# Kernel optimization log

Hardware: AMD Instinct MI355X
Metric: run time of the kernel (lower is better)

## Reference

```python
"""Hybrid streaming encoder trunk: one inference step for two request groups that share weights.

Per layer (DEPTH layers):
  h = RMSNorm(x) * (1 + scale1(c)) + shift1(c)
  z = h @ w_in + b_in, one combined projection whose columns are split between the mLSTM branch,
      the HGRN2 branch and the two per-channel merge gates
  mLSTM branch (8 heads x 256): causal depthwise conv (width 4) + SiLU on q/k columns, exponential
      input gate, sigmoid forget gate, running-max stabiliser, chunkwise-parallel matrix memory,
      per-head RMSNorm, sigmoid output gate, projection to D_MODEL
  HGRN2 branch (16 heads, key/forget dim 128, value dim 128): forget gate with layer-wise lower bound,
      key = 1 - forget, chunkwise gated linear recurrence, per-head RMSNorm, sigmoid output gate,
      projection to D_MODEL
  merged = sigmoid(gA) * branchA + sigmoid(gB) * branchB ; x += gate1(c) * (merged @ w_o)
  h = RMSNorm(x) * (1 + scale2(c)) + shift2(c) ; x += gate2(c) * (relu(h @ w_up)^2 @ w_down)
Final RMSNorm.

All recurrences are exact per-frame causal recurrences; chunks of CHUNK frames are only a blocking
device, so a frame reads itself and earlier frames (which is within the chunk-causal reach).

Inputs:
  x_prompt (BATCH, SEQ, D_MODEL)          first SEQ frames of BATCH new streams (positions 0..SEQ-1)
  x_sample (DEC_BATCH, DEC_SEQ, D_MODEL)  next frames of DEC_BATCH running streams (positions PAST_LEN..)
  cache_conv    (DEPTH, DEC_BATCH, CONV_W-1, 2*MA_WIDTH)   last pre-conv mLSTM q/k rows
  state_mlstm_C (DEPTH, DEC_BATCH, MA_HEADS, MA_HEAD_DIM, MA_HEAD_DIM)  stabilised matrix memory
  state_mlstm_n (DEPTH, DEC_BATCH, MA_HEADS, MA_HEAD_DIM)  stabilised normaliser
  state_mlstm_m (DEPTH, DEC_BATCH, MA_HEADS)               running-max stabiliser
  state_hgrn    (DEPTH, DEC_BATCH, HB_HEADS, HB_KEY_DIM, HB_VAL_DIM)  HGRN2 expanded state
  c_prompt (BATCH, D_MODEL), c_sample (DEC_BATCH, D_MODEL)  conditioning vectors
  weights with leading DEPTH axis (final_g is (D_MODEL,))
Returns the tuple
  (y_prompt (BATCH, SEQ, D_MODEL), y_sample (DEC_BATCH, DEC_SEQ, D_MODEL),
   conv_p (DEPTH, BATCH, CONV_W-1, 2*MA_WIDTH), C_p (DEPTH, BATCH, MA_HEADS, MA_HEAD_DIM, MA_HEAD_DIM),
   n_p (DEPTH, BATCH, MA_HEADS, MA_HEAD_DIM), m_p (DEPTH, BATCH, MA_HEADS),
   S_p (DEPTH, BATCH, HB_HEADS, HB_KEY_DIM, HB_VAL_DIM),
   conv_s, C_s, n_s, m_s, S_s  (same layouts with DEC_BATCH))
"""
import jax, jax.numpy as jnp
from jax import lax
import numpy as np

D_MODEL = 2048
BATCH = 4
SEQ = 4096
DEPTH = 4
DEC_BATCH = 8
DEC_SEQ = 16

CHUNK = 64
MA_HEADS = 8
MA_HEAD_DIM = 256
MA_WIDTH = MA_HEADS * MA_HEAD_DIM
CONV_W = 4
HB_HEADS = 16
HB_KEY_DIM = 128
HB_VAL_DIM = 128
HB_WIDTH = HB_HEADS * HB_KEY_DIM
HB_VWIDTH = HB_HEADS * HB_VAL_DIM
D_FF = 4 * D_MODEL
N_IN = 4 * MA_WIDTH + 2 * HB_WIDTH + 2 * HB_VWIDTH + 2 * D_MODEL + 2 * MA_HEADS
EPS = 1e-6
NEG = -1e30


def rmsnorm(x, g):
    xf = x.astype(jnp.float32)
    y = xf * lax.rsqrt(jnp.mean(xf * xf, axis=-1, keepdims=True) + EPS)
    return (y * g.astype(jnp.float32)).astype(x.dtype)


def head_rmsnorm(h, g):
    y = h * lax.rsqrt(jnp.mean(h * h, axis=-1, keepdims=True) + EPS)
    return y.reshape(h.shape[:2] + (-1,)) * g.astype(jnp.float32)


def to_chunks(a, L):
    B, T = a.shape[:2]
    return jnp.swapaxes(a.reshape((B, T // L, L) + a.shape[2:]), 0, 1)


def from_chunks(a):
    a = jnp.swapaxes(a, 0, 1)
    return a.reshape((a.shape[0], a.shape[1] * a.shape[2]) + a.shape[3:])


def causal_dwconv(buf, u, w, b):
    full = jnp.concatenate([buf.astype(jnp.float32), u], axis=1)
    T = u.shape[1]
    wf = w.astype(jnp.float32)
    y = b.astype(jnp.float32) + full[:, 0:T] * wf[0]
    for j in range(1, CONV_W):
        y = y + full[:, j:j + T] * wf[j]
    return y, full[:, -(CONV_W - 1):]


def mlstm_step(carry, inp):
    c_mat, n_vec, m_run = carry
    q, k, v, ig, lf = inp
    L = q.shape[1]
    mask = jnp.tril(jnp.ones((L, L), dtype=bool))
    b = jnp.swapaxes(jnp.cumsum(lf, axis=1), 1, 2)
    igt = jnp.swapaxes(ig, 1, 2)
    log_d = jnp.where(mask, b[..., :, None] - b[..., None, :] + igt[..., None, :], NEG)
    log_inter = b + m_run[..., None]
    m_t = jnp.maximum(log_inter, jnp.max(log_d, axis=-1))
    d = jnp.exp(log_d - m_t[..., None])
    w_inter = jnp.exp(log_inter - m_t)
    s = jnp.einsum('blhd,bshd->bhls', q, k) * d
    num = (jnp.einsum('bhls,bshv->blhv', s, v)
           + jnp.swapaxes(w_inter, 1, 2)[..., None] * jnp.einsum('blhd,bhdv->blhv', q, c_mat))
    qn = jnp.sum(s, axis=-1) + w_inter * jnp.einsum('blhd,bhd->bhl', q, n_vec)
    denom = jnp.maximum(jnp.abs(qn), jnp.exp(-m_t))
    h = num / jnp.swapaxes(denom, 1, 2)[..., None]
    w_last = jnp.swapaxes(d[..., -1, :], 1, 2)[..., None]
    decay = w_inter[..., -1]
    c_new = decay[..., None, None] * c_mat + jnp.einsum('bshd,bshv->bhdv', k * w_last, v)
    n_new = decay[..., None] * n_vec + jnp.sum(k * w_last, axis=1)
    return (c_new, n_new, m_t[..., -1]), h


def mlstm_scan(q, k, v, ig, lf, c0, n0, m0):
    L = min(CHUNK, q.shape[1])
    xs = (to_chunks(q, L), to_chunks(k, L), to_chunks(v, L), to_chunks(ig, L), to_chunks(lf, L))
    init = (c0.astype(jnp.float32), n0.astype(jnp.float32), m0.astype(jnp.float32))
    (c1, n1, m1), h = lax.scan(mlstm_step, init, xs)
    return from_chunks(h), c1, n1, m1


def hgrn_step(s_mat, inp):
    q, k, v, lf = inp
    L = q.shape[1]
    mask = jnp.tril(jnp.ones((L, L), dtype=bool))[:, :, None, None]
    b = jnp.cumsum(lf, axis=1)
    decay = jnp.exp(jnp.where(mask, b[:, :, None] - b[:, None, :], NEG))
    a = jnp.einsum('btshd,bshd->bhts', decay * q[:, :, None], k)
    o = jnp.einsum('bhts,bshv->bthv', a, v) + jnp.einsum('bthd,bhdv->bthv', q * jnp.exp(b), s_mat)
    b_last = b[:, -1]
    s_new = (jnp.exp(b_last)[..., None] * s_mat
             + jnp.einsum('bshd,bshv->bhdv', k * jnp.exp(b_last[:, None] - b), v))
    return s_new, o


def hgrn_scan(q, k, v, lf, s0):
    L = min(CHUNK, q.shape[1])
    xs = (to_chunks(q, L), to_chunks(k, L), to_chunks(v, L), to_chunks(lf, L))
    s1, o = lax.scan(hgrn_step, s0.astype(jnp.float32), xs)
    return from_chunks(o), s1


def mixer_block(h, conv_buf, c0, n0, m0, s0, lb, w_in, b_in, conv_w, conv_b,
                ma_norm, hb_norm, w_br_a, w_br_b, w_o):
    B, T, _ = h.shape
    dt = h.dtype
    z = (h @ w_in + b_in).astype(jnp.float32)
    cuts = [int(i) for i in np.cumsum([2 * MA_WIDTH, MA_WIDTH, MA_WIDTH, HB_WIDTH, HB_WIDTH,
                                      HB_VWIDTH, HB_VWIDTH, D_MODEL, D_MODEL, MA_HEADS])]
    qk_a, v_a, o_a, q_b, f_b, i_b, og_b, g_a, g_b, ig_a, fg_a = jnp.split(z, cuts, axis=-1)
    qk_a, new_buf = causal_dwconv(conv_buf, qk_a, conv_w, conv_b)
    q_a, k_a = jnp.split(jax.nn.silu(qk_a), 2, axis=-1)
    q_a = q_a.reshape(B, T, MA_HEADS, MA_HEAD_DIM)
    k_a = k_a.reshape(B, T, MA_HEADS, MA_HEAD_DIM) * (MA_HEAD_DIM ** -0.5)
    v_a = v_a.reshape(B, T, MA_HEADS, MA_HEAD_DIM)
    h_a, c1, n1, m1 = mlstm_scan(q_a, k_a, v_a, ig_a, jax.nn.log_sigmoid(fg_a), c0, n0, m0)
    y_a = head_rmsnorm(h_a, ma_norm) * jax.nn.sigmoid(o_a)
    lb = lb.astype(jnp.float32)
    f_gate = lb + (1.0 - lb) * jax.nn.sigmoid(f_b)
    log_f = jnp.log(f_gate)
    k_b = (1.0 - lb) * jax.nn.sigmoid(-f_b)
    q_b = jax.nn.silu(q_b)
    hshape = (B, T, HB_HEADS, HB_KEY_DIM)
    h_b, s1 = hgrn_scan(q_b.reshape(hshape), k_b.reshape(hshape),
                        i_b.reshape(B, T, HB_HEADS, HB_VAL_DIM), log_f.reshape(hshape), s0)
    y_b = head_rmsnorm(h_b, hb_norm) * jax.nn.sigmoid(og_b)
    merged = (jax.nn.sigmoid(g_a) * (y_a.astype(dt) @ w_br_a)
              + jax.nn.sigmoid(g_b) * (y_b.astype(dt) @ w_br_b))
    out = merged.astype(dt) @ w_o
    return out, new_buf, c1, n1, m1, s1


def trunk(x, c, conv_c, st_c, st_n, st_m, st_s, lb_all, ada_w, ada_b, norm1_g, norm2_g,
          w_in, b_in, conv_w, conv_b, ma_norm, hb_norm, w_br_a, w_br_b, w_o, w_up, w_down, final_g):
    cs = jax.nn.silu(c)
    bufs, cms, nvs, mrs, sms = [], [], [], [], []
    for l in range(DEPTH):
        mod = (cs @ ada_w[l] + ada_b[l])[:, None, :]
        sh1, sc1, g1, sh2, sc2, g2 = jnp.split(mod, 6, axis=-1)
        h = rmsnorm(x, norm1_g[l]) * (1 + sc1) + sh1
        out, buf, c1, n1, m1, s1 = mixer_block(h, conv_c[l], st_c[l], st_n[l], st_m[l], st_s[l], lb_all[l],
                                               w_in[l], b_in[l], conv_w[l], conv_b[l], ma_norm[l], hb_norm[l],
                                               w_br_a[l], w_br_b[l], w_o[l])
        x = x + (g1 * out).astype(x.dtype)
        h = rmsnorm(x, norm2_g[l]) * (1 + sc2) + sh2
        u = jnp.square(jax.nn.relu(h @ w_up[l]))
        x = x + (g2 * (u @ w_down[l])).astype(x.dtype)
        bufs.append(buf); cms.append(c1); nvs.append(n1); mrs.append(m1); sms.append(s1)
    y = rmsnorm(x, final_g)
    return y, jnp.stack(bufs), jnp.stack(cms), jnp.stack(nvs), jnp.stack(mrs), jnp.stack(sms)


def setup_inputs(seed: int = 0) -> dict:
    key = jax.random.key(seed)
    ks = jax.random.split(key, 32)
    f32 = jnp.float32

    def nrm(k, shape, s):
        return jax.random.normal(k, shape, f32) * s

    D = D_MODEL
    b_in = nrm(ks[13], (DEPTH, N_IN), 0.02)
    fg_off = jax.random.uniform(ks[14], (DEPTH, MA_HEADS), f32, minval=3.0, maxval=6.0)
    b_in = b_in.at[:, N_IN - MA_HEADS:].add(fg_off)
    return {
        'x_prompt': nrm(ks[0], (BATCH, SEQ, D), 1.0),
        'x_sample': nrm(ks[1], (DEC_BATCH, DEC_SEQ, D), 1.0),
        'cache_conv': nrm(ks[2], (DEPTH, DEC_BATCH, CONV_W - 1, 2 * MA_WIDTH), 1.0),
        'state_mlstm_C': nrm(ks[3], (DEPTH, DEC_BATCH, MA_HEADS, MA_HEAD_DIM, MA_HEAD_DIM), 0.1),
        'state_mlstm_n': nrm(ks[4], (DEPTH, DEC_BATCH, MA_HEADS, MA_HEAD_DIM), 0.1),
        'state_mlstm_m': nrm(ks[5], (DEPTH, DEC_BATCH, MA_HEADS), 1.0),
        'state_hgrn': nrm(ks[6], (DEPTH, DEC_BATCH, HB_HEADS, HB_KEY_DIM, HB_VAL_DIM), 0.3),
        'c_prompt': nrm(ks[7], (BATCH, D), 1.0),
        'c_sample': nrm(ks[8], (DEC_BATCH, D), 1.0),
        'ada_w': nrm(ks[9], (DEPTH, D, 6 * D), 0.5 * D ** -0.5),
        'ada_b': nrm(ks[10], (DEPTH, 6 * D), 0.02),
        'norm1_g': 1.0 + nrm(ks[11], (DEPTH, D), 0.02),
        'norm2_g': 1.0 + nrm(ks[12], (DEPTH, D), 0.02),
        'w_in': nrm(ks[15], (DEPTH, D, N_IN), D ** -0.5),
        'b_in': b_in,
        'conv_w': nrm(ks[16], (DEPTH, CONV_W, 2 * MA_WIDTH), 0.5),
        'conv_b': nrm(ks[17], (DEPTH, 2 * MA_WIDTH), 0.02),
        'ma_norm': 1.0 + nrm(ks[18], (DEPTH, MA_WIDTH), 0.02),
        'hgrn_lb_raw': nrm(ks[19], (DEPTH, HB_WIDTH), 1.0),
        'hb_norm': 1.0 + nrm(ks[20], (DEPTH, HB_VWIDTH), 0.02),
        'w_br_a': nrm(ks[21], (DEPTH, MA_WIDTH, D), MA_WIDTH ** -0.5),
        'w_br_b': nrm(ks[22], (DEPTH, HB_VWIDTH, D), HB_VWIDTH ** -0.5),
        'w_o': nrm(ks[23], (DEPTH, D, D), D ** -0.5),
        'w_up': nrm(ks[24], (DEPTH, D, D_FF), D ** -0.5),
        'w_down': nrm(ks[25], (DEPTH, D_FF, D), D_FF ** -0.5),
        'final_g': 1.0 + nrm(ks[26], (D,), 0.02),
    }


def reference(x_prompt, x_sample, cache_conv, state_mlstm_C, state_mlstm_n, state_mlstm_m, state_hgrn,
              c_prompt, c_sample, ada_w, ada_b, norm1_g, norm2_g, w_in, b_in, conv_w, conv_b, ma_norm,
              hgrn_lb_raw, hb_norm, w_br_a, w_br_b, w_o, w_up, w_down, final_g):
    lb_sm = jax.nn.softmax(hgrn_lb_raw.astype(jnp.float32), axis=0)
    lb_all = jnp.cumsum(lb_sm, axis=0) - lb_sm[0]
    weights = (ada_w, ada_b, norm1_g, norm2_g, w_in, b_in, conv_w, conv_b, ma_norm, hb_norm,
               w_br_a, w_br_b, w_o, w_up, w_down, final_g)
    bp = x_prompt.shape[0]
    f32 = jnp.float32
    z_conv = jnp.zeros((DEPTH, bp, CONV_W - 1, 2 * MA_WIDTH), f32)
    z_c = jnp.zeros((DEPTH, bp, MA_HEADS, MA_HEAD_DIM, MA_HEAD_DIM), f32)
    z_n = jnp.zeros((DEPTH, bp, MA_HEADS, MA_HEAD_DIM), f32)
    z_m = jnp.zeros((DEPTH, bp, MA_HEADS), f32)
    z_s = jnp.zeros((DEPTH, bp, HB_HEADS, HB_KEY_DIM, HB_VAL_DIM), f32)
    y_prompt, conv_p, c_p, n_p, m_p, s_p = trunk(x_prompt, c_prompt, z_conv, z_c, z_n, z_m, z_s,
                                                 lb_all, *weights)
    y_sample, conv_s, c_s, n_s, m_s, s_s = trunk(x_sample, c_sample, cache_conv, state_mlstm_C,
                                                 state_mlstm_n, state_mlstm_m, state_hgrn,
                                                 lb_all, *weights)
    return (y_prompt, y_sample, conv_p, c_p, n_p, m_p, s_p, conv_s, c_s, n_s, m_s, s_s)
```

## Files before the change

### kernel.hip

```cpp
#include <hip/hip_runtime.h>
#include <cstdio>
#include <cstdint>
#ifndef MK_PER_PHASE
#define MK_PER_PHASE 0
#endif
namespace pg8 {
#define PG8_LAS __attribute__((address_space(3)))
typedef unsigned short bf16_t;
typedef short bf16x8 __attribute__((ext_vector_type(8)));
typedef float f32x4 __attribute__((ext_vector_type(4)));
typedef unsigned u32x4 __attribute__((ext_vector_type(4)));
constexpr int BM = 256, BK = 64, HALF = 128, HTB = HALF * BK * 2  , STAGE_BYTES = 8 * HTB, NXCD = 8, WGM = 8;

__host__ __device__ __forceinline__ int lds_byte(int r, int c) { const int st = (r >> 4) * 2 + (c >> 5), rr = r & 15, cc = c & 31, ob = rr * 64 + cc * 2; return st * 1024 + (ob ^ (((ob >> 9) & 1) << 5)); }
__host__ __device__ __forceinline__ void stage_rc(int b, int& R, int& C) { const int st = b / 1024, sb = b % 1024, swz = sb ^ (((sb >> 9) & 1) << 5); R = (st >> 1) * 16 + swz / 64; C = (st & 1) * 32 + (swz % 64) / 2; }
__host__ __device__ __forceinline__ int perm32(int rho) { const int n = rho >> 4, i = rho & 15; return 8 * (i >> 2) + 4 * n + (i & 3); }

struct Unit { int pm, pn, k0, nt, half; };
struct Gemm { const bf16_t* A; const bf16_t* Bt; int M, N, K; };

struct StaticOrder {
    int nM, nN, nwg, G, c;
    __host__ __device__ void init(int M, int N, int G_, int c_) { nM = M / BM; nN = N / BM; nwg = nM * nN; G = G_; c = c_; }
    __host__ __device__ __forceinline__ bool next(int i, Unit& u) const {
        const long L = (long)i * G + c; if (L >= nwg) return false;
        int wgid = (int)L; { const int q = nwg / NXCD, r = nwg % NXCD, xcd = wgid % NXCD, off = wgid / NXCD; wgid = (xcd < r ? xcd * (q + 1) : r * (q + 1) + (xcd - r) * q) + off; }
        const int nig = WGM * nN, gid = wgid / nig, fm = gid * WGM, gsz = (nM - fm) < WGM ? (nM - fm) : WGM;
        u.pm = fm + ((wgid % nig) % gsz); u.pn = (wgid % nig) / gsz; return true;
    }
    __device__ __forceinline__ void a_ready(const Unit&) const {}
    __device__ __forceinline__ void done(const Unit&) const {}
};

struct SplitOrder {
    int nM, nN, nwg, G, c, S, ntK, wgm;
    __device__ __forceinline__ void init(int Mfull, int N, int K, int S_, int G_, int c_, int wgm_ = WGM) { nM = Mfull / BM; nN = N / BM; nwg = nM * nN; G = G_; c = c_; S = S_; ntK = K / BK; wgm = wgm_; }
    __device__ __forceinline__ bool next(int i, Unit& u) const {
        const long L = (long)i * G + c; const bool full = L < nwg; const int j = full ? 0 : (int)(L - nwg);
        if (!full && j >= nN * S) return false;
        int wgid = full ? (int)L : 0; { const int q = nwg / NXCD, r = nwg % NXCD, xcd = wgid % NXCD, off = wgid / NXCD; wgid = (xcd < r ? xcd * (q + 1) : r * (q + 1) + (xcd - r) * q) + off; }
        const int nig = wgm * nN, gid = wgid / nig, fm = gid * wgm, gsz = (nM - fm) < wgm ? (nM - fm) : wgm;
        const int pm_f = fm + ((wgid % nig) % gsz), pn_f = (wgid % nig) / gsz;
        const int nts = ntK / S;
        const int pm = full ? pm_f : nM, pn = full ? pn_f : (j % nN), k0 = full ? 0 : (j / nN) * nts, nt = full ? ntK : nts, half = full ? 0 : 1;
        u = Unit{pm, pn, k0, nt, half}; return true;
    }
    __device__ __forceinline__ void a_ready(const Unit&) const {}
    __device__ __forceinline__ void done(const Unit&) const {}
};

__device__ __forceinline__ unsigned cvt_pk_bf16(float lo, float hi) { unsigned r; asm volatile("v_cvt_pk_bf16_f32 %0, %1, %2" : "=v"(r) : "v"(lo), "v"(hi)); return r; }
typedef float f32x2 __attribute__((ext_vector_type(2)));
template <class Epi, class Sched, bool ALIGN_EPI = false, bool SP2 = false>
__device__ __forceinline__ void gemm_phase(PG8_LAS unsigned char* lds, const Gemm g, const Sched& S, const Epi& E) {
    int tid_ = threadIdx.x; asm volatile("" : "+v"(tid_));
    const int tid = tid_, wid = __builtin_amdgcn_readfirstlane(tid >> 6), lane = tid & 63, wr = wid >> 2, wc = wid & 3, fr = lane & 15, fq = lane >> 4;
    const int K = g.K;
    unsigned voffA[2], voffB[2];
#pragma unroll
    for (int i = 0; i < 2; ++i) { int R, C; stage_rc(tid * 16 + i * 8192, R, C); const int Rb = Epi::PERM ? ((R & ~31) + perm32(R & 31)) : R;
        voffA[i] = (unsigned)(R * K + C) * 2u; voffB[i] = (unsigned)(Rb * K + C) * 2u; }
    const size_t kstep = (size_t)(BK * 2);
    const size_t hstep = (size_t)HALF * K * 2;
    const size_t tstep = 2 * hstep;
    const unsigned ldsw = (unsigned)wid * 1024u;
    const int aoff = lds_byte(wr * 64 + fr, fq * 8), boff = lds_byte(wc * 32 + fr, fq * 8);
#define PG8_SA(b, h) (((b) * 2 + (h)) * HTB)
#define PG8_SB(b, h) ((4 + (b) * 2 + (h)) * HTB)
#define PG8_STAGE(bufoff, gbase, voff) do { _Pragma("unroll") for (int _i = 0; _i < 2; ++_i) \
        __builtin_amdgcn_global_load_lds((const unsigned*)((const char*)(gbase) + (voff)[_i]), (PG8_LAS unsigned*)(lds + (bufoff) + ldsw + _i * 8192), 16, 0, 0); } while (0)
#define PG8_LDA(dst, b, h) do { _Pragma("unroll") for (int m = 0; m < 4; ++m) _Pragma("unroll") for (int k = 0; k < 2; ++k) dst[m][k] = *(const PG8_LAS bf16x8*)(lds + PG8_SA(b, h) + aoff + m * 2048 + k * 1024); } while (0)
#define PG8_LDB(dst, b, h) do { _Pragma("unroll") for (int n = 0; n < 2; ++n) _Pragma("unroll") for (int k = 0; k < 2; ++k) dst[n][k] = *(const PG8_LAS bf16x8*)(lds + PG8_SB(b, h) + boff + n * 2048 + k * 1024); } while (0)
#define PG8_MMA(ai, bj, At, Bt) do { __builtin_amdgcn_s_setprio(1); _Pragma("unroll") for (int m = 0; m < 4; ++m) _Pragma("unroll") for (int n = 0; n < 2; ++n) _Pragma("unroll") for (int k = 0; k < 2; ++k) \
        acc[ai][bj][m][n] = __builtin_amdgcn_mfma_f32_16x16x32_bf16(Bt[n][k], At[m][k], acc[ai][bj][m][n], 0, 0, 0); __builtin_amdgcn_s_setprio(0); } while (0)
#define PG8_WAIT_V(n) asm volatile("s_waitcnt vmcnt(" #n ")" ::: "memory")
#define PG8_WAIT_L(n) asm volatile("s_waitcnt lgkmcnt(" #n ")" ::: "memory")
#define PG8_BAR __builtin_amdgcn_s_barrier()
#define PG8_SCHED __builtin_amdgcn_sched_barrier(0)
    Unit cur, nxt; int ui = 0;
    if (!S.next(0, cur)) return;
    f32x4 acc[2][2][4][2];
#pragma unroll
    for (int a = 0; a < 2; ++a)
#pragma unroll
        for (int b = 0; b < 2; ++b)
#pragma unroll
            for (int m = 0; m < 4; ++m)
#pragma unroll
                for (int n = 0; n < 2; ++n) acc[a][b][m][n] = (f32x4){0.f, 0.f, 0.f, 0.f};
    bf16x8 At[4][2], B0[2][2], B1[2][2];
    const char* cA = (const char*)g.A + (size_t)cur.pm * tstep + (size_t)cur.k0 * kstep; const char* cB = (const char*)g.Bt + (size_t)cur.pn * tstep + (size_t)cur.k0 * kstep;
    S.a_ready(cur);
    if constexpr (SP2) {
        PG8_STAGE(PG8_SB(0, 0), cB, voffB); PG8_STAGE(PG8_SB(0, 1), cB + hstep, voffB); PG8_STAGE(PG8_SA(0, 0), cA, voffA); PG8_STAGE(PG8_SA(0, 1), cA + hstep, voffA);
        if (wr == 1) PG8_BAR;
        PG8_WAIT_V(2); PG8_BAR;
        PG8_STAGE(PG8_SB(1, 0), cB + kstep, voffB); PG8_STAGE(PG8_SA(1, 0), cA + kstep, voffA); PG8_STAGE(PG8_SB(1, 1), cB + hstep + kstep, voffB);
        PG8_WAIT_V(6); PG8_BAR;
    } else {
        PG8_STAGE(PG8_SB(0, 0), cB, voffB); PG8_STAGE(PG8_SA(0, 0), cA, voffA); PG8_STAGE(PG8_SB(0, 1), cB + hstep, voffB); PG8_STAGE(PG8_SA(0, 1), cA + hstep, voffA);
        if (wr == 1) PG8_BAR;
        PG8_WAIT_V(4); PG8_BAR;
        PG8_STAGE(PG8_SB(1, 0), cB + kstep, voffB); PG8_STAGE(PG8_SA(1, 0), cA + kstep, voffA); PG8_STAGE(PG8_SB(1, 1), cB + hstep + kstep, voffB);
        PG8_WAIT_V(6); PG8_BAR;
    }
    for (;;) {
        const bool has_next = S.next(ui + 1, nxt);
        const char* nA = has_next ? (const char*)g.A + (size_t)nxt.pm * tstep + (size_t)nxt.k0 * kstep : cA; const char* nB = has_next ? (const char*)g.Bt + (size_t)nxt.pn * tstep + (size_t)nxt.k0 * kstep : cB;
        const int nt = cur.nt; const bool fullrows = (cur.half == 0);
#ifdef PROBE_KTWICE
        _Pragma("nounroll") for (int pass_ = 0; pass_ < 2; ++pass_) { const char* nA_ = pass_ == 0 ? cA : nA; const char* nB_ = pass_ == 0 ? cB : nB;
#else
        { const char* nA_ = nA; const char* nB_ = nB;
#endif
        for (int t = 0; t < nt; t += 2) {
            const bool last = (t == nt - 2);
            const char* a1 = cA + (size_t)(t + 1) * kstep;
            const char* a2 = last ? nA_ : cA + (size_t)(t + 2) * kstep; const char* b2 = last ? nB_ : cB + (size_t)(t + 2) * kstep;
            const char* a3 = a2 + kstep; const char* b3 = b2 + kstep;
            if (last && has_next) S.a_ready(nxt);
            if constexpr (SP2) {
            PG8_LDB(B0, 0, 0); PG8_LDB(B1, 0, 1); PG8_SCHED; PG8_LDA(At, 0, 0); PG8_STAGE(PG8_SA(1, 1), a1 + hstep, voffA);
            PG8_WAIT_V(8); PG8_WAIT_L(0); PG8_BAR; PG8_MMA(0, 0, At, B0); PG8_MMA(0, 1, At, B1); PG8_BAR; PG8_SCHED;
            PG8_LDA(At, 0, 1); PG8_STAGE(PG8_SB(0, 0), b2, voffB); PG8_STAGE(PG8_SB(0, 1), b2 + hstep, voffB); PG8_STAGE(PG8_SA(0, 0), a2, voffA);
            PG8_WAIT_V(8); PG8_WAIT_L(0); PG8_BAR; if (fullrows) { PG8_MMA(1, 0, At, B0); PG8_MMA(1, 1, At, B1); } PG8_BAR; PG8_SCHED;
            PG8_LDB(B0, 1, 0); PG8_LDB(B1, 1, 1); PG8_SCHED; PG8_LDA(At, 1, 0); PG8_STAGE(PG8_SA(0, 1), a2 + hstep, voffA);
            PG8_WAIT_V(8); PG8_WAIT_L(0); PG8_BAR; PG8_MMA(0, 0, At, B0); PG8_MMA(0, 1, At, B1); PG8_BAR; PG8_SCHED;
            PG8_LDA(At, 1, 1); PG8_STAGE(PG8_SB(1, 0), b3, voffB); PG8_STAGE(PG8_SB(1, 1), b3 + hstep, voffB); PG8_STAGE(PG8_SA(1, 0), a3, voffA);
            PG8_WAIT_V(8); PG8_WAIT_L(0); PG8_BAR; if (fullrows) { PG8_MMA(1, 0, At, B0); PG8_MMA(1, 1, At, B1); } PG8_BAR; PG8_SCHED;
            } else {
            PG8_LDB(B0, 0, 0); PG8_SCHED; PG8_LDA(At, 0, 0); PG8_STAGE(PG8_SA(1, 1), a1 + hstep, voffA);
            PG8_WAIT_L(8); PG8_BAR; PG8_WAIT_L(0); PG8_MMA(0, 0, At, B0); PG8_BAR; PG8_SCHED;
            PG8_LDB(B1, 0, 1); PG8_STAGE(PG8_SB(0, 0), b2, voffB);
            PG8_BAR; PG8_WAIT_L(0); PG8_MMA(0, 1, At, B1); PG8_BAR;
            PG8_LDA(At, 0, 1); PG8_STAGE(PG8_SA(0, 0), a2, voffA);
            PG8_BAR; PG8_WAIT_L(0); if (fullrows) PG8_MMA(1, 0, At, B0); PG8_BAR; PG8_SCHED;
            PG8_STAGE(PG8_SB(0, 1), b2 + hstep, voffB);
            PG8_WAIT_V(6); PG8_BAR; if (fullrows) PG8_MMA(1, 1, At, B1); PG8_BAR;
            PG8_LDB(B0, 1, 0); PG8_SCHED; PG8_LDA(At, 1, 0); PG8_STAGE(PG8_SA(0, 1), a2 + hstep, voffA);
            PG8_WAIT_L(8); PG8_BAR; PG8_WAIT_L(0); PG8_MMA(0, 0, At, B0); PG8_BAR; PG8_SCHED;
            PG8_LDB(B1, 1, 1); PG8_STAGE(PG8_SB(1, 0), b3, voffB);
            PG8_BAR; PG8_WAIT_L(0); PG8_MMA(0, 1, At, B1); PG8_BAR;
            PG8_LDA(At, 1, 1); PG8_STAGE(PG8_SA(1, 0), a3, voffA);
            PG8_BAR; PG8_WAIT_L(0); if (fullrows) PG8_MMA(1, 0, At, B0); PG8_BAR; PG8_SCHED;
            PG8_STAGE(PG8_SB(1, 1), b3 + hstep, voffB);
            PG8_WAIT_V(6); PG8_BAR; if (fullrows) PG8_MMA(1, 1, At, B1); PG8_BAR;
            }
        }
        }
#ifdef PROBE_KTWICE
        _Pragma("unroll") for (int a_ = 0; a_ < 2; ++a_) _Pragma("unroll") for (int b_ = 0; b_ < 2; ++b_) _Pragma("unroll") for (int m_ = 0; m_ < 4; ++m_) _Pragma("unroll") for (int n_ = 0; n_ < 2; ++n_) acc[a_][b_][m_][n_] = acc[a_][b_][m_][n_] * 0.5f;
#endif
        if constexpr (ALIGN_EPI) { if (wr == 0) PG8_BAR; }
        if constexpr (!Epi::AFTER_DRAIN) { E(acc, cur, wr, wc, fr, fq);
#ifdef PROBE_EPI_TWICE
            if constexpr (Epi::IDEMPOTENT) { asm volatile("" ::: "memory"); E(acc, cur, wr, wc, fr, fq); }
#endif
            S.done(cur); }
        if (!has_next) break;
#pragma unroll
        for (int a = 0; a < 2; ++a)
#pragma unroll
            for (int b = 0; b < 2; ++b)
#pragma unroll
                for (int m = 0; m < 4; ++m)
#pragma unroll
                    for (int n = 0; n < 2; ++n) acc[a][b][m][n] = (f32x4){0.f, 0.f, 0.f, 0.f};
        cur = nxt; cA = nA; cB = nB; ++ui;
        if constexpr (ALIGN_EPI) { if (wr == 1) PG8_BAR; }
    }
    PG8_WAIT_V(0);
    if constexpr (!ALIGN_EPI) { if (wr == 0) PG8_BAR; }
    PG8_BAR;
    if constexpr (Epi::AFTER_DRAIN) { E.fused(acc, cur, wr, wc, fr, fq, lds, wid, lane); S.done(cur); }
#undef PG8_SA
#undef PG8_SB
#undef PG8_STAGE
#undef PG8_LDA
#undef PG8_LDB
#undef PG8_MMA
#undef PG8_WAIT_V
#undef PG8_WAIT_L
#undef PG8_BAR
#undef PG8_SCHED
}
}

constexpr int D = 2048, NB = 4, SEQ = 4096, DEPTH = 4, NSB = 8, SSEQ = 16;
constexpr int MPR = NB * SEQ;
constexpr int MS = NSB * SSEQ;
constexpr int M = MPR + MS;
constexpr int MP = 16640;
constexpr int NIN = 20496, NINP = 20736;
constexpr int DFF = 8192;
constexpr int ZQK = 0, ZVA = 4096, ZOA = 6144, ZQB = 8192, ZFB = 10240, ZIB = 12288, ZOGB = 14336, ZGA = 16384, ZGB = 18432, ZGT = 20480;
constexpr int MODW = 6 * D;
constexpr float EPS = 1e-6f;
constexpr int NCHUNKS = NB * (SEQ / 64) + NSB;

__device__ __forceinline__ int row_batch(int r) { int b = r < MPR ? (r >> 12) : 4 + ((r - MPR) >> 4); return b > 11 ? 11 : b; }
__device__ __forceinline__ float bf2f(unsigned short b) { return __uint_as_float(((unsigned)b) << 16); }
__device__ __forceinline__ float sigm(float x) { return __builtin_amdgcn_rcpf(1.0f + __expf(-x)); }

namespace pg8 {
__device__ __forceinline__ void unpack8(const u32x4 w, float (&f)[8]) {
    f[0] = __uint_as_float(w.x << 16); f[1] = __uint_as_float(w.x & 0xffff0000u); f[2] = __uint_as_float(w.y << 16); f[3] = __uint_as_float(w.y & 0xffff0000u);
    f[4] = __uint_as_float(w.z << 16); f[5] = __uint_as_float(w.z & 0xffff0000u); f[6] = __uint_as_float(w.w << 16); f[7] = __uint_as_float(w.w & 0xffff0000u);
}
struct EpiZ {
    static constexpr bool PERM = true, AFTER_DRAIN = false, IDEMPOTENT = true;
    bf16_t* Z; const float* bias; float* G;
    __device__ __forceinline__ void operator()(const f32x4 (&acc)[2][2][4][2], const Unit& u, int wr, int wc, int fr, int fq) const {
        const int row0 = u.pm * BM + wr * 64 + fr, col0 = u.pn * BM + wc * 32 + 8 * fq;
        const bool gates = (u.pn == 80) && (wc == 0) && (fq < 2);
        const f32x4 bb[2][2] = {{*(const f32x4*)(bias + col0), *(const f32x4*)(bias + col0 + 4)}, {*(const f32x4*)(bias + col0 + HALF), *(const f32x4*)(bias + col0 + HALF + 4)}};
#pragma unroll
        for (int bj = 0; bj < 2; ++bj) {
            const f32x4 b0 = bb[bj][0], b1 = bb[bj][1];
#pragma unroll
            for (int ai = 0; ai < 2; ++ai)
#pragma unroll
                for (int m = 0; m < 4; ++m) { const int row = row0 + ai * HALF + m * 16; bf16_t* rowp = Z + (size_t)row * NINP + col0;
                    const f32x4 v0 = acc[ai][bj][m][0] + b0, v1 = acc[ai][bj][m][1] + b1;
                    u32x4 w; w.x = cvt_pk_bf16(v0[0], v0[1]); w.y = cvt_pk_bf16(v0[2], v0[3]); w.z = cvt_pk_bf16(v1[0], v1[1]); w.w = cvt_pk_bf16(v1[2], v1[3]);
                    *(u32x4*)(rowp + bj * HALF) = w;
                    if (bj == 0 && gates) { float* gp = G + (size_t)row * 16 + 8 * fq; *(f32x4*)gp = v0; *(f32x4*)(gp + 4) = v1; } }
        }
    }
};
struct EpiGateTmp {
    static constexpr bool PERM = true, AFTER_DRAIN = false, IDEMPOTENT = false;
    const bf16_t* Zg; float* T;
    __device__ __forceinline__ void operator()(const f32x4 (&acc)[2][2][4][2], const Unit& u, int wr, int wc, int fr, int fq) const {
        const int row0 = u.pm * BM + wr * 64 + fr, col0 = u.pn * BM + wc * 32 + 8 * fq;
#pragma unroll
        for (int ai = 0; ai < 2; ++ai) {
            u32x4 gz[4][2];
#pragma unroll
            for (int m = 0; m < 4; ++m)
#pragma unroll
                for (int bj = 0; bj < 2; ++bj) gz[m][bj] = *(const u32x4*)(Zg + (size_t)(row0 + ai * HALF + m * 16) * NINP + col0 + bj * HALF);
#pragma unroll
            for (int m = 0; m < 4; ++m) { const int row = row0 + ai * HALF + m * 16;
#pragma unroll
                for (int bj = 0; bj < 2; ++bj) { const int c = col0 + bj * HALF; float gf[8]; unpack8(gz[m][bj], gf);
                    f32x4 v0 = acc[ai][bj][m][0], v1 = acc[ai][bj][m][1];
#pragma unroll
                    for (int j = 0; j < 4; ++j) { v0[j] *= sigm(gf[j]); v1[j] *= sigm(gf[4 + j]); }
                    float* tp = T + (size_t)row * D + c; *(f32x4*)tp = v0; *(f32x4*)(tp + 4) = v1; } }
            asm volatile("" ::: "memory");
        }
    }
};
struct EpiMerge {
    static constexpr bool PERM = true, AFTER_DRAIN = false, IDEMPOTENT = false;
    const bf16_t* Zg; const float* T; bf16_t* O;
    __device__ __forceinline__ void operator()(const f32x4 (&acc)[2][2][4][2], const Unit& u, int wr, int wc, int fr, int fq) const {
        const int row0 = u.pm * BM + wr * 64 + fr, col0 = u.pn * BM + wc * 32 + 8 * fq;
#pragma unroll
        for (int ai = 0; ai < 2; ++ai)
#pragma unroll
            for (int mp = 0; mp < 2; ++mp) {
                u32x4 gz[2][2]; f32x4 t0[2][2], t1[2][2];
#pragma unroll
                for (int mm = 0; mm < 2; ++mm)
#pragma unroll
                    for (int bj = 0; bj < 2; ++bj) { const int row = row0 + ai * HALF + (2 * mp + mm) * 16, c = col0 + bj * HALF; gz[mm][bj] = *(const u32x4*)(Zg + (size_t)row * NINP + c);
                        const float* tp = T + (size_t)row * D + c; t0[mm][bj] = *(const f32x4*)tp; t1[mm][bj] = *(const f32x4*)(tp + 4); }
#pragma unroll
                for (int mm = 0; mm < 2; ++mm)
#pragma unroll
                    for (int bj = 0; bj < 2; ++bj) { const int m = 2 * mp + mm, row = row0 + ai * HALF + m * 16, c = col0 + bj * HALF; float gf[8]; unpack8(gz[mm][bj], gf);
                        f32x4 v0 = t0[mm][bj], v1 = t1[mm][bj];
#pragma unroll
                        for (int j = 0; j < 4; ++j) { v0[j] += acc[ai][bj][m][0][j] * sigm(gf[j]); v1[j] += acc[ai][bj][m][1][j] * sigm(gf[4 + j]); }
                        u32x4 w; w.x = cvt_pk_bf16(v0[0], v0[1]); w.y = cvt_pk_bf16(v0[2], v0[3]); w.z = cvt_pk_bf16(v1[0], v1[1]); w.w = cvt_pk_bf16(v1[2], v1[3]);
                        *(u32x4*)(O + (size_t)row * D + c) = w; }
                asm volatile("" ::: "memory");
            }
    }
};
struct EpiResid {
    static constexpr bool PERM = false, AFTER_DRAIN = false, IDEMPOTENT = false;
    float* X; const float* gate; const float* Xsrc;
    __device__ __forceinline__ void operator()(const f32x4 (&acc)[2][2][4][2], const Unit& u, int wr, int wc, int fr, int fq) const {
        const int row0 = u.pm * BM + wr * 64 + fr, col0 = u.pn * BM + wc * 32 + 4 * fq;
        if (!u.half) {
            const float* gp = gate + (size_t)row_batch(u.pm * BM) * MODW + col0;
            const f32x4 gv[2][2] = {{*(const f32x4*)gp, *(const f32x4*)(gp + 16)}, {*(const f32x4*)(gp + HALF), *(const f32x4*)(gp + HALF + 16)}};
#pragma unroll
            for (int ai = 0; ai < 2; ++ai) {
                f32x4 xv[4][2][2];
#pragma unroll
                for (int m = 0; m < 4; ++m)
#pragma unroll
                    for (int bj = 0; bj < 2; ++bj)
#pragma unroll
                        for (int n = 0; n < 2; ++n) xv[m][bj][n] = *(const f32x4*)(Xsrc + (size_t)(row0 + ai * HALF + m * 16) * D + col0 + bj * HALF + n * 16);
#pragma unroll
                for (int m = 0; m < 4; ++m)
#pragma unroll
                    for (int bj = 0; bj < 2; ++bj)
#pragma unroll
                        for (int n = 0; n < 2; ++n) *(f32x4*)(X + (size_t)(row0 + ai * HALF + m * 16) * D + col0 + bj * HALF + n * 16) = xv[m][bj][n] + gv[bj][n] * acc[ai][bj][m][n];
                asm volatile("" ::: "memory");
            }
        } else {
#pragma unroll
            for (int m = 0; m < 4; ++m) { const int row = row0 + m * 16; const float* gp = gate + (size_t)row_batch(row) * MODW + col0; float* xp = X + (size_t)row * D + col0;
#pragma unroll
                for (int bj = 0; bj < 2; ++bj)
#pragma unroll
                    for (int n = 0; n < 2; ++n) { const int o = bj * HALF + n * 16; const f32x4 d = *(const f32x4*)(gp + o) * acc[0][bj][m][n];
#pragma unroll
                        for (int e = 0; e < 4; ++e) __hip_atomic_fetch_add(xp + o + e, d[e], __ATOMIC_RELAXED, __HIP_MEMORY_SCOPE_AGENT); } }
        }
    }
};
struct EpiRelu2 {
    static constexpr bool PERM = true, AFTER_DRAIN = false, IDEMPOTENT = true;
    bf16_t* O; int ldc;
    __device__ __forceinline__ void operator()(const f32x4 (&acc)[2][2][4][2], const Unit& u, int wr, int wc, int fr, int fq) const {
        const int row0 = u.pm * BM + wr * 64 + fr, col0 = u.pn * BM + wc * 32 + 8 * fq;
#pragma unroll
        for (int ai = 0; ai < 2; ++ai)
#pragma unroll
            for (int m = 0; m < 4; ++m) { bf16_t* rowp = O + (size_t)(row0 + ai * HALF + m * 16) * ldc + col0;
#pragma unroll
                for (int bj = 0; bj < 2; ++bj) { f32x4 v0 = acc[ai][bj][m][0], v1 = acc[ai][bj][m][1];
#pragma unroll
                    for (int j = 0; j < 4; ++j) { const float a = fmaxf(v0[j], 0.f), b = fmaxf(v1[j], 0.f); v0[j] = a * a; v1[j] = b * b; }
                    u32x4 w; w.x = cvt_pk_bf16(v0[0], v0[1]); w.y = cvt_pk_bf16(v0[2], v0[3]); w.z = cvt_pk_bf16(v1[0], v1[1]); w.w = cvt_pk_bf16(v1[2], v1[3]);
                    *(u32x4*)(rowp + bj * HALF) = w; } }
    }
};
}

constexpr size_t MiB = 1u << 20;
constexpr size_t WS_CTL = 0, CTL_ZERO_BYTES = 1 * MiB;
constexpr size_t WS_MOD = 1 * MiB;
constexpr size_t WS_LB = 4 * MiB;
constexpr size_t WS_BIN = 4 * MiB + 65536;
constexpr size_t WS_E1 = 5 * MiB, WS_E2 = 8 * MiB;
constexpr size_t WS_G = 11 * MiB;
constexpr size_t WS_W = 16 * MiB;
constexpr size_t W_WIN = 0, W_WBA = 81 * MiB, W_WBB = 89 * MiB, W_WO = 97 * MiB, W_WUP = 105 * MiB, W_WDN = 137 * MiB, W_LAYER = 169 * MiB;
constexpr size_t WS_X = 692 * MiB;
constexpr size_t WS_H = 822 * MiB;
constexpr size_t WS_Z = 887 * MiB;
constexpr size_t WS_QA = 1546 * MiB;
constexpr size_t WS_KA = 1611 * MiB;
constexpr size_t WS_QB = 1676 * MiB;
constexpr size_t WS_KB = 1741 * MiB;
constexpr size_t WS_HA = 1806 * MiB;
constexpr size_t WS_HB = 1936 * MiB;
constexpr size_t WS_GP = 2066 * MiB;
constexpr size_t WS_END = 2072 * MiB;
static_assert((size_t)NINP * D * 2 <= 81 * MiB && (size_t)MP * NINP * 2 <= (WS_QA - WS_Z) && (size_t)MP * D * 2 == 65 * MiB && WS_W + 4 * W_LAYER <= WS_X, "ws map");
constexpr int CW_BAR = 4096;

constexpr size_t O_YP = 0, O_YS = O_YP + (size_t)MPR * D, O_CONVP = O_YS + (size_t)MS * D, O_CP = O_CONVP + (size_t)DEPTH * NB * 3 * 4096,
    O_NP = O_CP + (size_t)DEPTH * NB * 8 * 65536, O_MP = O_NP + (size_t)DEPTH * NB * 8 * 256, O_SP = O_MP + (size_t)DEPTH * NB * 8,
    O_CONVS = O_SP + (size_t)DEPTH * NB * 16 * 16384, O_CS = O_CONVS + (size_t)DEPTH * NSB * 3 * 4096, O_NS = O_CS + (size_t)DEPTH * NSB * 8 * 65536,
    O_MS = O_NS + (size_t)DEPTH * NSB * 8 * 256, O_SS = O_MS + (size_t)DEPTH * NSB * 8, O_END = O_SS + (size_t)DEPTH * NSB * 16 * 16384;

constexpr int RING_OFF = 0, RING_BYTES = 131072;
constexpr int LDS_BYTES = 155648;
constexpr int MISC_OFF = LDS_BYTES - 256;
constexpr int SC_Q = 0, SC_K = 33792, SC_VT = 67584, SC_VW = 79104, SC_CT = 90624, SC_P = 132864, SC_H = 142080, SC_END = 151296;
constexpr int LQB = 528;
constexpr int LVB = 144;
constexpr int HS_Q = 0, HS_K = 17408, HS_VT = 34816, HS_ST = 44032, HS_P = 61440, HS_H = 70656;
constexpr int LHB = 272;
static_assert(SC_END <= MISC_OFF, "LDS map");

#define GAS __attribute__((address_space(1)))
#define LAS __attribute__((address_space(3)))
#define DI __device__ __forceinline__
typedef unsigned short bf16;
typedef float f32x4 __attribute__((ext_vector_type(4)));
typedef unsigned u32x2 __attribute__((ext_vector_type(2)));
typedef unsigned u32x4 __attribute__((ext_vector_type(4)));
typedef short bf16x8 __attribute__((ext_vector_type(8)));
typedef GAS unsigned gu32;
#define RLX_AGENT __ATOMIC_RELAXED, __HIP_MEMORY_SCOPE_AGENT
#define LDS_WAIT() asm volatile("s_waitcnt lgkmcnt(0)" ::: "memory")
#define VM_WAIT() asm volatile("s_waitcnt vmcnt(0)" ::: "memory")
DI unsigned f2bf(float f) { unsigned u = __float_as_uint(f); return (u + 0x7fffu + ((u >> 16) & 1u)) >> 16; }
DI unsigned pk2(float lo, float hi) { return f2bf(lo) | (f2bf(hi) << 16); }
DI float wave_sum(float v) {
#pragma unroll
    for (int o = 1; o < 64; o <<= 1) v += __shfl_xor(v, o);
    return v;
}
DI unsigned cvtpk(float lo, float hi) { unsigned r; asm volatile("v_cvt_pk_bf16_f32 %0, %1, %2" : "=v"(r) : "v"(lo), "v"(hi)); return r; }
DI float logsig(float x) { return fminf(x, 0.f) - __logf(1.0f + __expf(-fabsf(x))); }
#define XB_TMO      128
#define XB_XCNT(j)  (256  + 64 * (j))
#define XB_XSUB(j)  (1280 + 64 * (j))
#define XB_XGEN(j)  (2304 + 64 * (j))
#define XB_TOP      3328
#define XB_TOPGEN   3392
#define XCD_BAR_WORDS 3456
#define XB_SPIN_CAP (1u << 18)

__device__ __forceinline__ unsigned xb_ld(unsigned* p)              { return __hip_atomic_load(p, __ATOMIC_RELAXED, __HIP_MEMORY_SCOPE_AGENT); }
__device__ __forceinline__ unsigned xb_add(unsigned* p, unsigned v) { return __hip_atomic_fetch_add(p, v, __ATOMIC_RELAXED, __HIP_MEMORY_SCOPE_AGENT); }
__device__ __forceinline__ unsigned xb_xcc_id() { return (unsigned)__builtin_amdgcn_s_getreg((3 << 11) | 20) & 0xFu; }
#define XB_SPIN(cond, bar) do { unsigned _sp = 0; while (cond) { __builtin_amdgcn_s_sleep(1); \
    if ((++_sp & 255u) == 0u) { if (xb_ld(&(bar)[XB_TMO])) break; if (_sp > XB_SPIN_CAP) { atomicAdd(&(bar)[XB_TMO], 1u); break; } } } } while (0)

__device__ __forceinline__ bool xb_tid0() { int t = threadIdx.x; asm volatile("" : "+v"(t)); return t == 0; }
struct XcdBarrier {
    unsigned* bar; unsigned x;
    volatile LAS unsigned* st;
};

__device__ __forceinline__ XcdBarrier xcd_barrier_post(unsigned* bar, volatile LAS unsigned* st) {
    XcdBarrier b; b.bar = bar; b.x = xb_xcc_id(); b.st = st;
    if (xb_tid0()) (void)xb_add(&bar[XB_XCNT(b.x)], 1u);
    return b;
}
__device__ __forceinline__ void xcd_barrier_complete(unsigned* bar, unsigned x, unsigned& nloc, unsigned& nx) {
    const unsigned G = gridDim.x * gridDim.y * gridDim.z;
    unsigned sum, cnt, mine, sp = 0u;
    for (;;) {
        sum = 0u; cnt = 0u; mine = 0u;
#pragma unroll
        for (unsigned j = 0; j < 16; ++j) { const unsigned c = xb_ld(&bar[XB_XCNT(j)]); sum += c; cnt += (c > 0u) ? 1u : 0u; mine = (j == x) ? c : mine; }
        if (sum == G) break;
        __builtin_amdgcn_s_sleep(1);
        if ((++sp & 255u) == 0u) { if (xb_ld(&bar[XB_TMO])) break; if (sp > XB_SPIN_CAP) { atomicAdd(&bar[XB_TMO], 1u); break; } }
    }
    nloc = mine > 0u ? mine : 1u; nx = cnt > 0u ? cnt : 1u;
}

__device__ __forceinline__ void xcd_barrier(const XcdBarrier& b) {
    asm volatile("s_waitcnt vmcnt(0)" ::: "memory");
    __syncthreads();
    if (xb_tid0()) {
        unsigned* bar = b.bar;
        __builtin_amdgcn_s_waitcnt(0);
        unsigned nloc = b.st[0], nx = b.st[1];
        if (nloc == 0u) { xcd_barrier_complete(bar, b.x, nloc, nx); b.st[0] = nloc; b.st[1] = nx; }
        const unsigned old = xb_add(&bar[XB_XSUB(b.x)], 1u);
        const unsigned gen = old / nloc;
        if (old + 1u == (gen + 1u) * nloc) {
            __builtin_amdgcn_fence(__ATOMIC_RELEASE, "agent");
            asm volatile("s_waitcnt vmcnt(0)" ::: "memory");
            const unsigned og = xb_add(&bar[XB_TOP], 1u);
            const unsigned tg = og / nx;
            if (og + 1u == (tg + 1u) * nx) xb_add(&bar[XB_TOPGEN], 1u);
            else XB_SPIN(xb_ld(&bar[XB_TOPGEN]) == tg, bar);
            __builtin_amdgcn_fence(__ATOMIC_ACQUIRE, "agent");
            xb_add(&bar[XB_XGEN(b.x)], 1u);
            asm volatile("s_waitcnt vmcnt(0)" ::: "memory");
        } else {
            XB_SPIN(xb_ld(&bar[XB_XGEN(b.x)]) == gen, bar);
            __builtin_amdgcn_fence(__ATOMIC_ACQUIRE, "agent");
            asm volatile("s_waitcnt vmcnt(0)" ::: "memory");
        }
    }
    __syncthreads();
}

struct Ctx { LAS unsigned char* lds; unsigned char* ws; const float* const* in; float* out; int tid, lane, wave, G, bid; };

struct TItem { const float* W; bf16* WT; int K, Nsrc, k0, n0; };
DI void p0_item_decode(const Ctx& F, int it, TItem& t) {
    constexpr int I0 = 32 * (NINP / 64), I1 = 32 * 32, I4 = 32 * 128, I5 = 128 * 32, IL = I0 + 3 * I1 + I4 + I5;
    const int l = it / IL; int r = it % IL; unsigned char* wl = F.ws + WS_W + (size_t)l * W_LAYER; const float* const* in = F.in;
    const float* W; bf16* WT; int K, Nsrc, Npad;
    if (r < I0) { W = in[13] + (size_t)l * D * NIN; WT = (bf16*)(wl + W_WIN); K = D; Nsrc = NIN; Npad = NINP; }
    else if ((r -= I0) < I1) { W = in[20] + (size_t)l * D * D; WT = (bf16*)(wl + W_WBA); K = D; Nsrc = D; Npad = D; }
    else if ((r -= I1) < I1) { W = in[21] + (size_t)l * D * D; WT = (bf16*)(wl + W_WBB); K = D; Nsrc = D; Npad = D; }
    else if ((r -= I1) < I1) { W = in[22] + (size_t)l * D * D; WT = (bf16*)(wl + W_WO); K = D; Nsrc = D; Npad = D; }
    else if ((r -= I1) < I4) { W = in[23] + (size_t)l * D * DFF; WT = (bf16*)(wl + W_WUP); K = D; Nsrc = DFF; Npad = DFF; }
    else { r -= I4; W = in[24] + (size_t)l * DFF * D; WT = (bf16*)(wl + W_WDN); K = DFF; Nsrc = D; Npad = D; }
    const int nblk = Npad / 64; t.W = W; t.WT = WT; t.K = K; t.Nsrc = Nsrc; t.k0 = 64 * (r / nblk); t.n0 = 64 * (r % nblk);
}
DI void p0_item_load(const TItem& t, int lane, f32x4 (&v)[16]) {
    const int nq = lane & 15, kr = lane >> 4, n = t.n0 + 4 * nq; const bool ok = n < t.Nsrc;
#pragma unroll
    for (int i = 0; i < 16; ++i) v[i] = ok ? *(const GAS f32x4*)(t.W + (size_t)(t.k0 + 4 * i + kr) * t.Nsrc + n) : (f32x4){0.f, 0.f, 0.f, 0.f};
}
DI void p0_item_store(const TItem& t, int lane, const f32x4 (&v)[16], LAS float* scr) {
    const int nq = lane & 15, kr = lane >> 4;
#pragma unroll
    for (int i = 0; i < 16; ++i) { LAS float* s = scr + (4 * i + kr) * 65 + 4 * nq; s[0] = v[i].x; s[1] = v[i].y; s[2] = v[i].z; s[3] = v[i].w; }
    LDS_WAIT(); asm volatile("" ::: "memory");
#pragma unroll
    for (int j = 0; j < 8; ++j) { const int pr = lane + 64 * j, nn = pr >> 3, c = pr & 7; const LAS float* s = scr + (8 * c) * 65 + nn;
        u32x4 o; o.x = cvtpk(s[0 * 65], s[1 * 65]); o.y = cvtpk(s[2 * 65], s[3 * 65]); o.z = cvtpk(s[4 * 65], s[5 * 65]); o.w = cvtpk(s[6 * 65], s[7 * 65]);
        *(GAS u32x4*)(t.WT + (size_t)(t.n0 + nn) * t.K + t.k0 + 8 * c) = o; }
    LDS_WAIT(); asm volatile("" ::: "memory");
}

DI void p0_prologue(const Ctx& F) {
    const float* const* in = F.in;
    const int gw = F.bid * 8 + F.wave, NGW = F.G * 8;
    const int gt = F.bid * 512 + F.tid, NGT = F.G * 512;
    {
        LAS float* csT = (LAS float*)F.lds;
        LAS float* red = (LAS float*)(F.lds + 98304);
        for (int i = F.tid; i < 12 * D; i += 512) { const int r = i / D, k = i % D; const float c = r < 4 ? in[7][r * D + k] : in[8][(r - 4) * D + k]; csT[k * 12 + r] = c * sigm(c); }
        __syncthreads();
        float* MOD = (float*)(F.ws + WS_MOD);
        for (int u = F.bid; u < DEPTH * (MODW / 256); u += F.G) {
            const int l = u / (MODW / 256), j0 = (u % (MODW / 256)) * 256;
            const float* wp = in[9] + (size_t)l * D * MODW + (size_t)(256 * F.wave) * MODW + j0 + 4 * F.lane;
            f32x4 acc[12];
#pragma unroll
            for (int r = 0; r < 12; ++r) acc[r] = (f32x4){0.f, 0.f, 0.f, 0.f};
#pragma unroll 8
            for (int k = 0; k < 256; ++k) { const f32x4 w = *(const GAS f32x4*)(wp + (size_t)k * MODW); const LAS f32x4* cp = (const LAS f32x4*)(csT + (256 * F.wave + k) * 12);
                const f32x4 c0 = cp[0], c1 = cp[1], c2 = cp[2];
                acc[0] += w * c0[0]; acc[1] += w * c0[1]; acc[2] += w * c0[2]; acc[3] += w * c0[3]; acc[4] += w * c1[0]; acc[5] += w * c1[1]; acc[6] += w * c1[2]; acc[7] += w * c1[3];
                acc[8] += w * c2[0]; acc[9] += w * c2[1]; acc[10] += w * c2[2]; acc[11] += w * c2[3]; }
#pragma unroll
            for (int hf = 0; hf < 2; ++hf) {
#pragma unroll
                for (int r = 0; r < 6; ++r) *(LAS f32x4*)(red + ((F.wave * 6 + r) * 256 + 4 * F.lane)) = acc[6 * hf + r];
                __syncthreads();
                for (int i = F.tid; i < 6 * 256; i += 512) { const int r = i / 256, c = i % 256; float s = 0.f;
#pragma unroll
                    for (int w = 0; w < 8; ++w) s += red[(w * 6 + r) * 256 + c];
                    MOD[((size_t)l * 12 + 6 * hf + r) * MODW + j0 + c] = s + in[10][(size_t)l * MODW + j0 + c]; }
                __syncthreads();
            }
        }
    }
    {
        LAS float* scr = (LAS float*)(F.lds + F.wave * 16640);
        constexpr int IL = 32 * (NINP / 64) + 3 * 32 * 32 + 32 * 128 + 128 * 32, NIT = DEPTH * IL;
        f32x4 va[16], vb[16]; TItem ta, tb;
        int it = gw;
        if (it < NIT) { p0_item_decode(F, it, ta); p0_item_load(ta, F.lane, va); }
        while (it < NIT) {
            const int itn = it + NGW;
            if (itn < NIT) { p0_item_decode(F, itn, tb); p0_item_load(tb, F.lane, vb); }
            p0_item_store(ta, F.lane, va, scr);
            it = itn; if (it >= NIT) break;
            const int itn2 = it + NGW;
            if (itn2 < NIT) { p0_item_decode(F, itn2, ta); p0_item_load(ta, F.lane, va); }
            p0_item_store(tb, F.lane, vb, scr);
            it = itn2;
        }
    }
    {
        f32x4* Xs = (f32x4*)(F.ws + WS_X) + (size_t)MPR * D / 4; const f32x4* xs = (const f32x4*)in[1];
        for (size_t i = gt; i < (size_t)MS * D / 4; i += NGT) Xs[i] = xs[i];
        const size_t pad0 = (size_t)M * D * 2 / 16, pad1 = (size_t)MP * D * 2 / 16;
        u32x4* h4 = (u32x4*)(F.ws + WS_H); u32x4* a4 = (u32x4*)(F.ws + WS_QA); u32x4* b4 = (u32x4*)(F.ws + WS_KA);
        for (size_t i = pad0 + gt; i < pad1; i += NGT) { const u32x4 z = {0u, 0u, 0u, 0u}; h4[i] = z; a4[i] = z; b4[i] = z; }
    }
    {
        float* LB = (float*)(F.ws + WS_LB);
        for (int d = gt; d < 2048; d += NGT) { float r[4], mx = -1e30f;
#pragma unroll
            for (int l = 0; l < 4; ++l) { r[l] = in[18][l * 2048 + d]; mx = fmaxf(mx, r[l]); }
            float e[4], s = 0.f;
#pragma unroll
            for (int l = 0; l < 4; ++l) { e[l] = __expf(r[l] - mx); s += e[l]; }
            const float inv = 1.0f / s; float cum = 0.f;
#pragma unroll
            for (int l = 0; l < 4; ++l) { if (l > 0) cum += e[l] * inv; LB[l * 2048 + d] = cum; } }
        float* BIN = (float*)(F.ws + WS_BIN);
        for (int i = gt; i < DEPTH * NINP; i += NGT) { const int l = i / NINP, c = i % NINP; BIN[i] = c < NIN ? in[14][(size_t)l * NIN + c] : 0.f; }
    }
}

DI void norm_phase(const Ctx& F, const float* gain, const float* modl  , int sh_off, int sc_off, const float* Xp  ) {
    const int gw = F.bid * 8 + F.wave, NGW = F.G * 8;
    const float* X = (const float*)(F.ws + WS_X); bf16* H = (bf16*)(F.ws + WS_H);
    for (int row = gw; row < M; row += NGW) {
        const GAS f32x4* xr = (const GAS f32x4*)((row < MPR ? Xp : X) + (size_t)row * D) + F.lane;
        f32x4 v[8]; float ss = 0.f;
#pragma unroll
        for (int j = 0; j < 8; ++j) { v[j] = xr[64 * j]; ss += (v[j].x * v[j].x + v[j].y * v[j].y) + (v[j].z * v[j].z + v[j].w * v[j].w); }
        const float rs = rsqrtf(wave_sum(ss) * (1.0f / D) + EPS);
        const float* mb = modl + (size_t)row_batch(row) * MODW;
        GAS u32x2* o8 = (GAS u32x2*)(H + (size_t)row * D) + F.lane;
#pragma unroll
        for (int j = 0; j < 8; ++j) { const int c = 4 * F.lane + 256 * j; const f32x4 g = *(const f32x4*)(gain + c), sc = *(const f32x4*)(mb + sc_off + c), sh = *(const f32x4*)(mb + sh_off + c);
            const f32x4 y = (v[j] * rs) * g * (sc + 1.0f) + sh; u32x2 w; w.x = pk2(y.x, y.y); w.y = pk2(y.z, y.w); o8[64 * j] = w; }
    }
}
DI void final_norm_phase(const Ctx& F) {
    const int gw = F.bid * 8 + F.wave, NGW = F.G * 8;
    const float* X = (const float*)(F.ws + WS_X); const float* gain = F.in[25];
    for (int row = gw; row < M; row += NGW) {
        const GAS f32x4* xr = (const GAS f32x4*)(X + (size_t)row * D) + F.lane;
        f32x4 v[8]; float ss = 0.f;
#pragma unroll
        for (int j = 0; j < 8; ++j) { v[j] = xr[64 * j]; ss += (v[j].x * v[j].x + v[j].y * v[j].y) + (v[j].z * v[j].z + v[j].w * v[j].w); }
        const float rs = rsqrtf(wave_sum(ss) * (1.0f / D) + EPS);
        GAS f32x4* o = (GAS f32x4*)(F.out + (size_t)row * D) + F.lane;
#pragma unroll
        for (int j = 0; j < 8; ++j) { const f32x4 g = *(const f32x4*)(gain + 4 * F.lane + 256 * j); o[64 * j] = (v[j] * rs) * g; }
    }
}

DI void prep_phase(const Ctx& F, int l) {
    const bf16* Z = (const bf16*)(F.ws + WS_Z);
    bf16* QA = (bf16*)(F.ws + WS_QA); bf16* KA = (bf16*)(F.ws + WS_KA); bf16* QB = (bf16*)(F.ws + WS_QB); bf16* KB = (bf16*)(F.ws + WS_KB);
    float* E1 = (float*)(F.ws + WS_E1); float* E2 = (float*)(F.ws + WS_E2);
    const float* LB = (const float*)(F.ws + WS_LB) + l * 2048;
    constexpr int NGC = 12, NCONV = M / 16, NHG = NCHUNKS * 8;
    const float* G = (const float*)(F.ws + WS_G); float* GP = (float*)(F.ws + WS_GP);
    const bool chainblk = F.bid < NGC && F.G > 2 * NGC;
    const int it_step = F.G > 2 * NGC ? (chainblk ? NGC + NCONV + NHG : F.G - NGC) : F.G;
    for (int it0 = F.bid; it0 < NGC + NCONV + NHG; it0 += it_step) {
        if (it0 < NGC) {
            const int chain = it0 * 8 + F.wave, lane = F.lane;
            const bool sample = chain >= 32; const int cc = sample ? chain - 32 : chain, b = cc >> 3, h = cc & 7;
            const int row0 = sample ? MPR + b * SSEQ : b * SEQ, nchunk = sample ? 1 : SEQ / 64, Tv = sample ? SSEQ : 64;
            float m_prev = sample ? F.in[5][((size_t)l * NSB + b) * 8 + h] : 0.f;
            for (int c = 0; c < nchunk; ++c) {
                const int r0 = row0 + 64 * c;
                const float igv = lane < Tv ? G[(size_t)(r0 + lane) * 16 + h] : -1e30f; const float lfv = lane < Tv ? logsig(G[(size_t)(r0 + lane) * 16 + 8 + h]) : 0.f;
                float bc = lfv;
#pragma unroll
                for (int o = 1; o < 64; o <<= 1) { const float y = __shfl_up(bc, o); if (lane >= o) bc += y; }
                float gm = igv - bc;
#pragma unroll
                for (int o = 1; o < 64; o <<= 1) { const float y = __shfl_up(gm, o); if (lane >= o) gm = fmaxf(gm, y); }
                const float mt = bc + fmaxf(gm, m_prev);
                const float winter = __expf(bc + m_prev - mt), enm = __expf(-mt);
                const float m_last = __shfl(mt, 63), b_last = __shfl(bc, 63);
                const float wlast = __expf(b_last - bc + igv - m_last);
                if (lane < Tv) { float* gp = GP + ((size_t)(r0 + lane) * 8 + h) * 8; *(f32x4*)gp = (f32x4){bc - mt, igv - bc, winter, enm}; *(f32x4*)(gp + 4) = (f32x4){wlast, mt, 0.f, 0.f}; }
                m_prev = m_last;
            }
            continue;
        }
        const int it = it0 - NGC;
        if (it < NCONV) {
            const int r0 = it * 16, c0 = 8 * F.tid; const bool sample = r0 >= MPR;
            const int t0 = sample ? 0 : (r0 & (SEQ - 1)); const int bs = sample ? (r0 - MPR) >> 4 : (r0 >> 12);
            float w[4][8], cb[8];
#pragma unroll
            for (int j = 0; j < 4; ++j) { const f32x4 a = *(const f32x4*)(F.in[15] + ((size_t)l * 4 + j) * 4096 + c0), b = *(const f32x4*)(F.in[15] + ((size_t)l * 4 + j) * 4096 + c0 + 4);
                w[j][0] = a.x; w[j][1] = a.y; w[j][2] = a.z; w[j][3] = a.w; w[j][4] = b.x; w[j][5] = b.y; w[j][6] = b.z; w[j][7] = b.w; }
            { const f32x4 a = *(const f32x4*)(F.in[16] + (size_t)l * 4096 + c0), b = *(const f32x4*)(F.in[16] + (size_t)l * 4096 + c0 + 4);
                cb[0] = a.x; cb[1] = a.y; cb[2] = a.z; cb[3] = a.w; cb[4] = b.x; cb[5] = b.y; cb[6] = b.z; cb[7] = b.w; }
            float z0[8], z1[8], z2[8];
            if (t0 == 0) {
                if (sample) { const float* cc = F.in[2] + (((size_t)l * NSB + bs) * 3) * 4096 + c0;
#pragma unroll
                    for (int e = 0; e < 8; ++e) { z0[e] = cc[e]; z1[e] = cc[4096 + e]; z2[e] = cc[8192 + e]; } }
                else {
#pragma unroll
                    for (int e = 0; e < 8; ++e) { z0[e] = 0.f; z1[e] = 0.f; z2[e] = 0.f; } }
            } else {
                pg8::unpack8(*(const u32x4*)(Z + (size_t)(r0 - 3) * NINP + c0), z0); pg8::unpack8(*(const u32x4*)(Z + (size_t)(r0 - 2) * NINP + c0), z1); pg8::unpack8(*(const u32x4*)(Z + (size_t)(r0 - 1) * NINP + c0), z2);
            }
            const bool last = sample || (t0 + 16 == SEQ);
            float* cout = F.out + (sample ? O_CONVS + (((size_t)l * NSB + bs) * 3) * 4096 : O_CONVP + (((size_t)l * NB + bs) * 3) * 4096) + c0;
#pragma unroll
            for (int rr = 0; rr < 16; ++rr) {
                float z3[8]; pg8::unpack8(*(const u32x4*)(Z + (size_t)(r0 + rr) * NINP + c0), z3);
                float y[8];
#pragma unroll
                for (int e = 0; e < 8; ++e) { const float a = cb[e] + w[0][e] * z0[e] + w[1][e] * z1[e] + w[2][e] * z2[e] + w[3][e] * z3[e]; y[e] = a * sigm(a); }
                if (c0 < 2048) { u32x4 o; o.x = pk2(y[0], y[1]); o.y = pk2(y[2], y[3]); o.z = pk2(y[4], y[5]); o.w = pk2(y[6], y[7]); *(u32x4*)(QA + (size_t)(r0 + rr) * D + c0) = o; }
                else { u32x4 o; o.x = pk2(y[0] * 0.0625f, y[1] * 0.0625f); o.y = pk2(y[2] * 0.0625f, y[3] * 0.0625f); o.z = pk2(y[4] * 0.0625f, y[5] * 0.0625f); o.w = pk2(y[6] * 0.0625f, y[7] * 0.0625f);
                    *(u32x4*)(KA + (size_t)(r0 + rr) * D + (c0 - 2048)) = o; }
                if (last && rr >= 13) { float* cp = cout + (size_t)(rr - 13) * 4096; *(f32x4*)cp = (f32x4){z3[0], z3[1], z3[2], z3[3]}; *(f32x4*)(cp + 4) = (f32x4){z3[4], z3[5], z3[6], z3[7]}; }
#pragma unroll
                for (int e = 0; e < 8; ++e) { z0[e] = z1[e]; z1[e] = z2[e]; z2[e] = z3[e]; }
            }
        } else {
            const int hi = it - NCONV, ci = hi >> 3, cbase = (hi & 7) * 256, d = F.tid & 255, hf = F.tid >> 8;
            const bool sample = ci >= NB * 64; const int r0 = sample ? MPR + (ci - NB * 64) * 16 : ci * 64; const int Tv = sample ? 16 : 64;
            LAS unsigned char* FBs = F.lds; LAS unsigned char* QBs = F.lds + 32768; LAS float* xch = (LAS float*)(F.lds + 65536);
#pragma unroll
            for (int i = 0; i < 4; ++i) { const int idx = F.tid + 512 * i, rr = idx >> 5, sg = idx & 31;
                if (rr < Tv) { *(LAS u32x4*)(FBs + rr * 512 + sg * 16) = *(const GAS u32x4*)(Z + (size_t)(r0 + rr) * NINP + ZFB + cbase + 8 * sg);
                               *(LAS u32x4*)(QBs + rr * 512 + sg * 16) = *(const GAS u32x4*)(Z + (size_t)(r0 + rr) * NINP + ZQB + cbase + 8 * sg); } }
            __syncthreads();
            const float lb = LB[cbase + d], oml = 1.0f - lb;
            float bc[32]; float run = 0.f;
#pragma unroll
            for (int i = 0; i < 32; ++i) { const int t = 32 * hf + i;
                if (t < Tv) { const float fb = fminf(fmaxf(bf2f(*(const LAS unsigned short*)(FBs + t * 512 + d * 2)), -30.f), 30.f); const float f = lb + oml * __builtin_amdgcn_rcpf(1.0f + __expf(-fb)); run += fmaxf(__logf(f), -60.0f); }
                bc[i] = run; }
            if (hf == 0) xch[d] = run;
            __syncthreads();
            const float base = hf ? xch[d] : 0.f; const float bR = hf ? base : run;
            if (hf) { E1[(size_t)ci * 2048 + cbase + d] = __expf(bR); E2[(size_t)ci * 2048 + cbase + d] = __expf(run); }
#pragma unroll
            for (int i = 0; i < 32; ++i) { const int t = 32 * hf + i;
                if (t < Tv) { const float fb = fminf(fmaxf(bf2f(*(const LAS unsigned short*)(FBs + t * 512 + d * 2)), -30.f), 30.f), qv = bf2f(*(const LAS unsigned short*)(QBs + t * 512 + d * 2));
                    const float e = __expf(-fb), s = __builtin_amdgcn_rcpf(1.0f + e), bt = base + bc[i];
                    const float q = qv * sigm(qv) * __expf(bt - bR), k = oml * e * s * __expf(bR - bt);
                    *(LAS unsigned short*)(QBs + t * 512 + d * 2) = (unsigned short)f2bf(q); *(LAS unsigned short*)(FBs + t * 512 + d * 2) = (unsigned short)f2bf(k); } }
            __syncthreads();
#pragma unroll
            for (int i = 0; i < 4; ++i) { const int idx = F.tid + 512 * i, rr = idx >> 5, sg = idx & 31;
                if (rr < Tv) { *(GAS u32x4*)(QB + (size_t)(r0 + rr) * D + cbase + 8 * sg) = *(const LAS u32x4*)(QBs + rr * 512 + sg * 16);
                               *(GAS u32x4*)(KB + (size_t)(r0 + rr) * D + cbase + 8 * sg) = *(const LAS u32x4*)(FBs + rr * 512 + sg * 16); } }
            __syncthreads();
        }
    }
}

DI void headnorm_phase(const Ctx& F, int l) {
    const int gw = F.bid * 8 + F.wave, NGW = F.G * 8;
    const bf16* Z = (const bf16*)(F.ws + WS_Z); const bf16* HA = (const bf16*)(F.ws + WS_HA); const bf16* HB = (const bf16*)(F.ws + WS_HB);
    bf16* YA = (bf16*)(F.ws + WS_QA); bf16* YB = (bf16*)(F.ws + WS_KA);
    const float* ga = F.in[17] + (size_t)l * 2048; const float* gb = F.in[19] + (size_t)l * 2048;
    for (int row = gw; row < M; row += NGW) {
        u32x4 ha[4], hb[4], oa[4], ob[4];
#pragma unroll
        for (int j = 0; j < 4; ++j) { const int c = 512 * j + 8 * F.lane;
            ha[j] = *(const GAS u32x4*)(HA + (size_t)row * D + c); hb[j] = *(const GAS u32x4*)(HB + (size_t)row * D + c);
            oa[j] = *(const GAS u32x4*)(Z + (size_t)row * NINP + ZOA + c); ob[j] = *(const GAS u32x4*)(Z + (size_t)row * NINP + ZOGB + c); }
#pragma unroll
        for (int j = 0; j < 4; ++j) { const int c = 512 * j + 8 * F.lane;
            { float hv[8], ov[8]; pg8::unpack8(ha[j], hv); pg8::unpack8(oa[j], ov); float ss = 0.f;
#pragma unroll
              for (int e = 0; e < 8; ++e) ss += hv[e] * hv[e];
#pragma unroll
              for (int o = 1; o < 32; o <<= 1) ss += __shfl_xor(ss, o);
              const float rs = rsqrtf(ss * (1.0f / 256.0f) + EPS); const f32x4 g0 = *(const f32x4*)(ga + c), g1 = *(const f32x4*)(ga + c + 4); float y[8];
#pragma unroll
              for (int e = 0; e < 8; ++e) y[e] = hv[e] * rs * (e < 4 ? g0[e] : g1[e - 4]) * sigm(ov[e]);
              u32x4 w; w.x = pk2(y[0], y[1]); w.y = pk2(y[2], y[3]); w.z = pk2(y[4], y[5]); w.w = pk2(y[6], y[7]); *(GAS u32x4*)(YA + (size_t)row * D + c) = w; }
            { float hv[8], ov[8]; pg8::unpack8(hb[j], hv); pg8::unpack8(ob[j], ov); float ss = 0.f;
#pragma unroll
              for (int e = 0; e < 8; ++e) ss += hv[e] * hv[e];
#pragma unroll
              for (int o = 1; o < 16; o <<= 1) ss += __shfl_xor(ss, o);
              const float rs = rsqrtf(ss * (1.0f / 128.0f) + EPS); const f32x4 g0 = *(const f32x4*)(gb + c), g1 = *(const f32x4*)(gb + c + 4); float y[8];
#pragma unroll
              for (int e = 0; e < 8; ++e) y[e] = hv[e] * rs * (e < 4 ? g0[e] : g1[e - 4]) * sigm(ov[e]);
              u32x4 w; w.x = pk2(y[0], y[1]); w.y = pk2(y[2], y[3]); w.z = pk2(y[4], y[5]); w.w = pk2(y[6], y[7]); *(GAS u32x4*)(YB + (size_t)row * D + c) = w; }
        }
    }
}

DI bf16x8 frag(const LAS unsigned char* base, int row, int ldb, int kbyte) { return *(const LAS bf16x8*)(base + row * ldb + kbyte); }
DI bf16x8 frag_t(const LAS unsigned char* base, int k0, int ldb, int col) {
    const LAS unsigned short* p = (const LAS unsigned short*)(base + k0 * ldb + col * 2); bf16x8 r;
#pragma unroll
    for (int j = 0; j < 8; ++j) r[j] = (short)p[j * (ldb / 2)];
    return r;
}
#define LBAR() do { asm volatile("s_waitcnt lgkmcnt(0)" ::: "memory"); __builtin_amdgcn_s_barrier(); asm volatile("" ::: "memory"); } while (0)
#ifndef PROBE_ST
#define PROBE_ST 1
#endif
#ifndef PROBE_S2
#define PROBE_S2 1
#endif
#ifndef PROBE_S3
#define PROBE_S3 1
#endif
#ifndef PROBE_S4
#define PROBE_S4 1
#endif
#define PROBE_LOOP(n) int reps_ = (n); asm volatile("" : "+s"(reps_)); _Pragma("nounroll") for (int rp_ = 0; rp_ < reps_; ++rp_)
#define MFMA16(a, b, c) __builtin_amdgcn_mfma_f32_16x16x32_bf16((a), (b), (c), 0, 0, 0)

DI void mlstm_unit(LAS unsigned char* lds, const bf16* QA, const bf16* KA, const bf16* Z, const float* GP, bf16* HA,
                   int row0, int nchunk, int Tv, int h, int vs, const float* C0, const float* n0, const float* m0p, float* Cout, float* nout, float* mout) {
    int tid_ = threadIdx.x; asm volatile("" : "+v"(tid_));
    const int tid = tid_, lane = tid & 63, W = __builtin_amdgcn_readfirstlane(tid >> 6), g = lane >> 4, li = lane & 15;
    LAS unsigned char* Qs = lds + SC_Q; LAS unsigned char* Ks = lds + SC_K; LAS unsigned char* VT = lds + SC_VT; LAS unsigned char* VW = lds + SC_VW;
    LAS unsigned char* CTs = lds + SC_CT; LAS unsigned char* Ps = lds + SC_P; LAS unsigned char* Hs = lds + SC_H;
    f32x4 cacc[2][5];
#pragma unroll
    for (int di = 0; di < 2; ++di)
#pragma unroll
        for (int vi = 0; vi < 5; ++vi)
#pragma unroll
            for (int r = 0; r < 4; ++r) { const int d = 16 * (2 * W + di) + 4 * g + r; float v = 0.f;
                if (C0) { if (vi < 4) v = C0[(size_t)d * 256 + 64 * vs + 16 * vi + li]; else if (li == 0) v = n0[d]; }
                cacc[di][vi][r] = v; }
    float m_prev = m0p ? *m0p : 0.f;
    for (int i = tid; i < 16 * 72; i += 512) { const int rr = 64 + i / 72, cc = i % 72;
        *(LAS unsigned short*)(VT + rr * LVB + cc * 2) = (rr == 64 && cc < 64) ? (unsigned short)0x3F80 : (unsigned short)0; *(LAS unsigned short*)(VW + rr * LVB + cc * 2) = 0; }
    u32x4 pq[4], pk[4]; u32x2 pva, pvb; f32x4 pg0, pg1;
#define ML_PREFETCH(c) do { const int r0_ = row0 + 64 * (c); \
        _Pragma("unroll") for (int i = 0; i < 4; ++i) { const int idx = tid + 512 * i, rr = idx >> 5, sg = idx & 31; \
            if (rr < Tv) { pq[i] = *(const GAS u32x4*)(QA + (size_t)(r0_ + rr) * D + 256 * h + 8 * sg); pk[i] = *(const GAS u32x4*)(KA + (size_t)(r0_ + rr) * D + 256 * h + 8 * sg); } \
            else { pq[i] = (u32x4){0u, 0u, 0u, 0u}; pk[i] = (u32x4){0u, 0u, 0u, 0u}; } } \
        { const int fp = tid & 31, vq = tid >> 5; const bf16* vp_ = Z + (size_t)(r0_ + 2 * fp) * NINP + ZVA + 256 * h + 64 * vs + 4 * vq; \
          pva = 2 * fp < Tv ? *(const GAS u32x2*)vp_ : (u32x2){0u, 0u}; pvb = 2 * fp + 1 < Tv ? *(const GAS u32x2*)(vp_ + NINP) : (u32x2){0u, 0u}; } \
        if (lane < Tv) { const float* gp_ = GP + ((size_t)(r0_ + lane) * 8 + h) * 8; pg0 = *(const GAS f32x4*)gp_; pg1 = *(const GAS f32x4*)(gp_ + 4); } \
        else { pg0 = (f32x4){0.f, -1e30f, 0.f, 1.f}; pg1 = (f32x4){0.f, 0.f, 0.f, 0.f}; } } while (0)
    ML_PREFETCH(0);
    for (int c = 0; c < nchunk; ++c) {
        const int r0 = row0 + 64 * c;
        const float gx = pg0[0], gy = pg0[1], winter = pg0[2], enm = pg0[3], wlast = pg1[0];
        const float m_last = __shfl(pg1[1], Tv - 1), decay = __shfl(winter, Tv - 1);
        { PROBE_LOOP(PROBE_ST) { asm volatile("" ::: "memory");
#pragma unroll
        for (int i = 0; i < 4; ++i) { const int idx = tid + 512 * i, rr = idx >> 5, sg = idx & 31; *(LAS u32x4*)(Qs + rr * LQB + sg * 16) = pq[i]; *(LAS u32x4*)(Ks + rr * LQB + sg * 16) = pk[i]; }
        {
          const int fp = tid & 31, vq = tid >> 5; const float wa = __shfl(wlast, 2 * fp), wb = __shfl(wlast, 2 * fp + 1);
          const unsigned a0 = pva.x, a1 = pva.y, b0 = pvb.x, b1 = pvb.y;
          const unsigned r0w = (a0 & 0xffffu) | (b0 << 16), r1w = (a0 >> 16) | (b0 & 0xffff0000u), r2w = (a1 & 0xffffu) | (b1 << 16), r3w = (a1 >> 16) | (b1 & 0xffff0000u);
          const unsigned s0w = cvtpk(__uint_as_float(a0 << 16) * wa, __uint_as_float(b0 << 16) * wb), s1w = cvtpk(__uint_as_float(a0 & 0xffff0000u) * wa, __uint_as_float(b0 & 0xffff0000u) * wb);
          const unsigned s2w = cvtpk(__uint_as_float(a1 << 16) * wa, __uint_as_float(b1 << 16) * wb), s3w = cvtpk(__uint_as_float(a1 & 0xffff0000u) * wa, __uint_as_float(b1 & 0xffff0000u) * wb);
          LAS unsigned char* vt = VT + (4 * vq) * LVB + 4 * fp; LAS unsigned char* vw = VW + (4 * vq) * LVB + 4 * fp;
          *(LAS unsigned*)(vt) = r0w; *(LAS unsigned*)(vt + LVB) = r1w; *(LAS unsigned*)(vt + 2 * LVB) = r2w; *(LAS unsigned*)(vt + 3 * LVB) = r3w;
          *(LAS unsigned*)(vw) = s0w; *(LAS unsigned*)(vw + LVB) = s1w; *(LAS unsigned*)(vw + 2 * LVB) = s2w; *(LAS unsigned*)(vw + 3 * LVB) = s3w; }
        if (W == 0) *(LAS unsigned short*)(VW + 64 * LVB + lane * 2) = (unsigned short)(cvtpk(wlast, wlast) & 0xffffu);
#pragma unroll
        for (int di = 0; di < 2; ++di)
#pragma unroll
            for (int vi = 0; vi < 5; ++vi) { u32x2 w; w.x = cvtpk(cacc[di][vi][0], cacc[di][vi][1]); w.y = cvtpk(cacc[di][vi][2], cacc[di][vi][3]);
                *(LAS u32x2*)(CTs + (16 * vi + li) * LQB + (16 * (2 * W + di) + 4 * g) * 2) = w; }
        } }
        LBAR();
        if (c + 1 < nchunk) ML_PREFETCH(c + 1);
        { PROBE_LOOP(PROBE_S2)
        { asm volatile("" ::: "memory");
            const int tt = W & 3, sh = W >> 2;
            f32x4 sacc[2] = {{0.f, 0.f, 0.f, 0.f}, {0.f, 0.f, 0.f, 0.f}};
#pragma unroll
            for (int kk = 0; kk < 8; ++kk) { const bf16x8 bq = frag(Qs, 16 * tt + li, LQB, 64 * kk + 16 * g);
#pragma unroll
                for (int i = 0; i < 2; ++i) if (2 * sh + i <= tt) { const bf16x8 ak = frag(Ks, 16 * (2 * sh + i) + li, LQB, 64 * kk + 16 * g); sacc[i] = MFMA16(ak, bq, sacc[i]); } }
            const int t = 16 * tt + li; const float xt = __shfl(gx, t);
#pragma unroll
            for (int i = 0; i < 2; ++i) { float p[4];
#pragma unroll
                for (int r = 0; r < 4; ++r) { const int s = 16 * (2 * sh + i) + 4 * g + r; const float ys = __shfl(gy, s);
                    p[r] = (s <= t) ? sacc[i][r] * __expf(xt + ys) : 0.f; }
                u32x2 w; w.x = cvtpk(p[0], p[1]); w.y = cvtpk(p[2], p[3]); *(LAS u32x2*)(Ps + t * LVB + (16 * (2 * sh + i) + 4 * g) * 2) = w; }
        } }
        LBAR();
        { PROBE_LOOP(PROBE_S3)
        { asm volatile("" ::: "memory");
            const int tt = W & 3, vh = W >> 2; const int vt0 = 2 * vh, vt1 = 2 * vh + 1;
            f32x4 a1[3], a2[3];
#pragma unroll
            for (int i = 0; i < 3; ++i) { a1[i] = (f32x4){0.f, 0.f, 0.f, 0.f}; a2[i] = (f32x4){0.f, 0.f, 0.f, 0.f}; }
#pragma unroll
            for (int kk = 0; kk < 2; ++kk) { const bf16x8 ap = frag(Ps, 16 * tt + li, LVB, 64 * kk + 16 * g);
                a1[0] = MFMA16(ap, frag(VT, 16 * vt0 + li, LVB, 64 * kk + 16 * g), a1[0]); a1[1] = MFMA16(ap, frag(VT, 16 * vt1 + li, LVB, 64 * kk + 16 * g), a1[1]);
                a1[2] = MFMA16(ap, frag(VT, 64 + li, LVB, 64 * kk + 16 * g), a1[2]); }
#pragma unroll
            for (int kk = 0; kk < 8; ++kk) { const bf16x8 aq = frag(Qs, 16 * tt + li, LQB, 64 * kk + 16 * g);
                a2[0] = MFMA16(aq, frag(CTs, 16 * vt0 + li, LQB, 64 * kk + 16 * g), a2[0]); a2[1] = MFMA16(aq, frag(CTs, 16 * vt1 + li, LQB, 64 * kk + 16 * g), a2[1]);
                a2[2] = MFMA16(aq, frag(CTs, 64 + li, LQB, 64 * kk + 16 * g), a2[2]); }
#pragma unroll
            for (int r = 0; r < 4; ++r) { const int t = 16 * tt + 4 * g + r; const float wi = __shfl(winter, t), en = __shfl(enm, t);
                const float o2 = a1[2][r] + wi * a2[2][r]; const float qn = __shfl(o2, lane & 48); const float inv = __builtin_amdgcn_rcpf(fmaxf(fabsf(qn), en));
                const unsigned hw = cvtpk((a1[0][r] + wi * a2[0][r]) * inv, (a1[1][r] + wi * a2[1][r]) * inv);
                *(LAS unsigned short*)(Hs + t * LVB + (16 * vt0 + li) * 2) = (unsigned short)(hw & 0xffffu); *(LAS unsigned short*)(Hs + t * LVB + (16 * vt1 + li) * 2) = (unsigned short)(hw >> 16); }
        } }
#pragma unroll
        for (int di = 0; di < 2; ++di)
#pragma unroll
            for (int vi = 0; vi < 5; ++vi) cacc[di][vi] = cacc[di][vi] * decay;
#pragma unroll
        for (int kk = 0; kk < 2; ++kk) { bf16x8 ak[2];
#pragma unroll
            for (int di = 0; di < 2; ++di) ak[di] = frag_t(Ks, 32 * kk + 8 * g, LQB, 16 * (2 * W + di) + li);
#pragma unroll
            for (int vi = 0; vi < 5; ++vi) { const bf16x8 bv = frag(VW, 16 * vi + li, LVB, 64 * kk + 16 * g);
#pragma unroll
                for (int di = 0; di < 2; ++di) cacc[di][vi] = MFMA16(ak[di], bv, cacc[di][vi]); } }
        if (PROBE_S4 > 1) { PROBE_LOOP(PROBE_S4 - 1) { asm volatile("" ::: "memory"); f32x4 dacc[2][5];
#pragma unroll
            for (int di = 0; di < 2; ++di)
#pragma unroll
                for (int vi = 0; vi < 5; ++vi) dacc[di][vi] = (f32x4){0.f, 0.f, 0.f, 0.f};
#pragma unroll
            for (int kk = 0; kk < 2; ++kk) { bf16x8 ak[2];
#pragma unroll
                for (int di = 0; di < 2; ++di) ak[di] = frag_t(Ks, 32 * kk + 8 * g, LQB, 16 * (2 * W + di) + li);
#pragma unroll
                for (int vi = 0; vi < 5; ++vi) { const bf16x8 bv = frag(VW, 16 * vi + li, LVB, 64 * kk + 16 * g);
#pragma unroll
                    for (int di = 0; di < 2; ++di) dacc[di][vi] = MFMA16(ak[di], bv, dacc[di][vi]); } }
#pragma unroll
            for (int di = 0; di < 2; ++di)
#pragma unroll
                for (int vi = 0; vi < 5; ++vi) asm volatile("" :: "v"(dacc[di][vi])); } }
        m_prev = m_last;
        LBAR();
        { const int rr = tid >> 3, sg = tid & 7; if (rr < Tv) *(GAS u32x4*)(HA + (size_t)(r0 + rr) * D + 256 * h + 64 * vs + 8 * sg) = *(const LAS u32x4*)(Hs + rr * LVB + sg * 16); }
    }
#undef ML_PREFETCH
#pragma unroll
    for (int di = 0; di < 2; ++di)
#pragma unroll
        for (int r = 0; r < 4; ++r) { const int d = 16 * (2 * W + di) + 4 * g + r;
#pragma unroll
            for (int vi = 0; vi < 4; ++vi) Cout[(size_t)d * 256 + 64 * vs + 16 * vi + li] = cacc[di][vi][r];
            if (vs == 0 && li == 0) nout[d] = cacc[di][4][r]; }
    if (vs == 0 && tid == 0) *mout = m_prev;
}

DI void hgrn_unit(LAS unsigned char* lds, const bf16* QB, const bf16* KB, const bf16* Z, const float* E1, const float* E2, bf16* HB,
                  int row0, int nchunk, int Tv, int h, int vs, int ci0, const float* S0, float* Sout) {
    int tid_ = threadIdx.x; asm volatile("" : "+v"(tid_));
    const int tid = tid_, lane = tid & 63, W = __builtin_amdgcn_readfirstlane(tid >> 6), g = lane >> 4, li = lane & 15;
    LAS unsigned char* Qs = lds + HS_Q; LAS unsigned char* Ks = lds + HS_K; LAS unsigned char* VT = lds + HS_VT; LAS unsigned char* STs = lds + HS_ST; LAS unsigned char* Ps = lds + HS_P; LAS unsigned char* Hs = lds + HS_H;
    f32x4 sacc[4];
#pragma unroll
    for (int vi = 0; vi < 4; ++vi)
#pragma unroll
        for (int r = 0; r < 4; ++r) sacc[vi][r] = S0 ? S0[(size_t)(16 * W + 4 * g + r) * 128 + 64 * vs + 16 * vi + li] : 0.f;
    u32x4 pq[2], pk[2]; u32x2 pva, pvb; f32x4 pe1, pe2;
#define HG_PREFETCH(c) do { const int r0_ = row0 + 64 * (c); \
        _Pragma("unroll") for (int i = 0; i < 2; ++i) { const int idx = tid + 512 * i, rr = idx >> 4, sg = idx & 15; \
            if (rr < Tv) { pq[i] = *(const GAS u32x4*)(QB + (size_t)(r0_ + rr) * D + 128 * h + 8 * sg); pk[i] = *(const GAS u32x4*)(KB + (size_t)(r0_ + rr) * D + 128 * h + 8 * sg); } \
            else { pq[i] = (u32x4){0u, 0u, 0u, 0u}; pk[i] = (u32x4){0u, 0u, 0u, 0u}; } } \
        { const int fp = tid & 31, vq = tid >> 5; const bf16* vp_ = Z + (size_t)(r0_ + 2 * fp) * NINP + ZIB + 128 * h + 64 * vs + 4 * vq; \
          pva = 2 * fp < Tv ? *(const GAS u32x2*)vp_ : (u32x2){0u, 0u}; pvb = 2 * fp + 1 < Tv ? *(const GAS u32x2*)(vp_ + NINP) : (u32x2){0u, 0u}; } \
        pe1 = *(const GAS f32x4*)(E1 + (size_t)(ci0 + (c)) * 2048 + 128 * h + 16 * W + 4 * g); pe2 = *(const GAS f32x4*)(E2 + (size_t)(ci0 + (c)) * 2048 + 128 * h + 16 * W + 4 * g); } while (0)
    HG_PREFETCH(0);
    for (int c = 0; c < nchunk; ++c) {
        const int r0 = row0 + 64 * c;
        const f32x4 e2 = pe2;
        f32x4 smid[4];
#pragma unroll
        for (int vi = 0; vi < 4; ++vi) smid[vi] = sacc[vi] * pe1;
#pragma unroll
        for (int i = 0; i < 2; ++i) { const int idx = tid + 512 * i, rr = idx >> 4, sg = idx & 15; *(LAS u32x4*)(Qs + rr * LHB + sg * 16) = pq[i]; *(LAS u32x4*)(Ks + rr * LHB + sg * 16) = pk[i]; }
        { const int fp = tid & 31, vq = tid >> 5; const unsigned a0 = pva.x, a1 = pva.y, b0 = pvb.x, b1 = pvb.y; LAS unsigned char* vt = VT + (4 * vq) * LVB + 4 * fp;
          *(LAS unsigned*)(vt) = (a0 & 0xffffu) | (b0 << 16); *(LAS unsigned*)(vt + LVB) = (a0 >> 16) | (b0 & 0xffff0000u); *(LAS unsigned*)(vt + 2 * LVB) = (a1 & 0xffffu) | (b1 << 16); *(LAS unsigned*)(vt + 3 * LVB) = (a1 >> 16) | (b1 & 0xffff0000u); }
#pragma unroll
        for (int vi = 0; vi < 4; ++vi) { u32x2 w; w.x = cvtpk(smid[vi][0], smid[vi][1]); w.y = cvtpk(smid[vi][2], smid[vi][3]); *(LAS u32x2*)(STs + (16 * vi + li) * LHB + (16 * W + 4 * g) * 2) = w; }
        LBAR();
        if (c + 1 < nchunk) HG_PREFETCH(c + 1);
        {
            const int tt = W & 3, sh = W >> 2;
            f32x4 a[2] = {{0.f, 0.f, 0.f, 0.f}, {0.f, 0.f, 0.f, 0.f}};
#pragma unroll
            for (int kk = 0; kk < 4; ++kk) { const bf16x8 bq = frag(Qs, 16 * tt + li, LHB, 64 * kk + 16 * g);
#pragma unroll
                for (int i = 0; i < 2; ++i) if (2 * sh + i <= tt) a[i] = MFMA16(frag(Ks, 16 * (2 * sh + i) + li, LHB, 64 * kk + 16 * g), bq, a[i]); }
            const int t = 16 * tt + li;
#pragma unroll
            for (int i = 0; i < 2; ++i) { float p[4];
#pragma unroll
                for (int r = 0; r < 4; ++r) { const int s = 16 * (2 * sh + i) + 4 * g + r; p[r] = (s <= t) ? a[i][r] : 0.f; }
                u32x2 w; w.x = cvtpk(p[0], p[1]); w.y = cvtpk(p[2], p[3]); *(LAS u32x2*)(Ps + t * LVB + (16 * (2 * sh + i) + 4 * g) * 2) = w; }
        }
        LBAR();
        {
            const int tt = W & 3, vh = W >> 2;
            f32x4 o[2] = {{0.f, 0.f, 0.f, 0.f}, {0.f, 0.f, 0.f, 0.f}};
#pragma unroll
            for (int kk = 0; kk < 2; ++kk) { const bf16x8 ap = frag(Ps, 16 * tt + li, LVB, 64 * kk + 16 * g);
#pragma unroll
                for (int i = 0; i < 2; ++i) o[i] = MFMA16(ap, frag(VT, 16 * (2 * vh + i) + li, LVB, 64 * kk + 16 * g), o[i]); }
#pragma unroll
            for (int kk = 0; kk < 4; ++kk) { const bf16x8 aq = frag(Qs, 16 * tt + li, LHB, 64 * kk + 16 * g);
#pragma unroll
                for (int i = 0; i < 2; ++i) o[i] = MFMA16(aq, frag(STs, 16 * (2 * vh + i) + li, LHB, 64 * kk + 16 * g), o[i]); }
#pragma unroll
            for (int r = 0; r < 4; ++r) { const int t = 16 * tt + 4 * g + r;
                const unsigned hw = cvtpk(o[0][r], o[1][r]); *(LAS unsigned short*)(Hs + t * LVB + (16 * (2 * vh) + li) * 2) = (unsigned short)(hw & 0xffffu); *(LAS unsigned short*)(Hs + t * LVB + (16 * (2 * vh + 1) + li) * 2) = (unsigned short)(hw >> 16); }
        }
#pragma unroll
        for (int vi = 0; vi < 4; ++vi) sacc[vi] = smid[vi];
#pragma unroll
        for (int kk = 0; kk < 2; ++kk) { const bf16x8 ak = frag_t(Ks, 32 * kk + 8 * g, LHB, 16 * W + li);
#pragma unroll
            for (int vi = 0; vi < 4; ++vi) sacc[vi] = MFMA16(ak, frag(VT, 16 * vi + li, LVB, 64 * kk + 16 * g), sacc[vi]); }
#pragma unroll
        for (int vi = 0; vi < 4; ++vi) sacc[vi] = sacc[vi] * e2;
        LBAR();
        { const int rr = tid >> 3, sg = tid & 7; if (rr < Tv) *(GAS u32x4*)(HB + (size_t)(r0 + rr) * D + 128 * h + 64 * vs + 8 * sg) = *(const LAS u32x4*)(Hs + rr * LVB + sg * 16); }
    }
#undef HG_PREFETCH
#pragma unroll
    for (int vi = 0; vi < 4; ++vi)
#pragma unroll
        for (int r = 0; r < 4; ++r) Sout[(size_t)(16 * W + 4 * g + r) * 128 + 64 * vs + 16 * vi + li] = sacc[vi][r];
}

DI void scan_phase(const Ctx& F, int l) {
    const bf16* Z = (const bf16*)(F.ws + WS_Z);
    const bf16* QA = (const bf16*)(F.ws + WS_QA); const bf16* KA = (const bf16*)(F.ws + WS_KA); const bf16* QB = (const bf16*)(F.ws + WS_QB); const bf16* KB = (const bf16*)(F.ws + WS_KB);
    const float* GP = (const float*)(F.ws + WS_GP); const float* E1 = (const float*)(F.ws + WS_E1); const float* E2 = (const float*)(F.ws + WS_E2);
    bf16* HA = (bf16*)(F.ws + WS_HA); bf16* HB = (bf16*)(F.ws + WS_HB);
    for (int u = F.bid; u < 768; u += F.G) {
        int type, idx, sample;
        if (u < 128) { type = 0; idx = u; sample = 0; } else if (u < 256) { type = 1; idx = u - 128; sample = 0; }
        else if (u < 384) { type = 1; idx = u - 256; sample = 1; } else if (u < 512) { type = 0; idx = u - 384; sample = 1; }
        else if (u < 640) { type = 1; idx = u - 512 + 128; sample = 1; } else { type = 0; idx = u - 640 + 128; sample = 1; }
        if (type == 0) {
            const int b = idx >> 5, h = (idx >> 2) & 7, vs = idx & 3;
            const size_t so = sample ? (size_t)l * NSB + b : (size_t)l * NB + b;
            const float* C0 = sample ? F.in[3] + (so * 8 + h) * 65536 : nullptr; const float* n0 = sample ? F.in[4] + (so * 8 + h) * 256 : nullptr; const float* m0 = sample ? F.in[5] + so * 8 + h : nullptr;
            float* Co = F.out + (sample ? O_CS : O_CP) + (so * 8 + h) * 65536; float* no = F.out + (sample ? O_NS : O_NP) + (so * 8 + h) * 256; float* mo = F.out + (sample ? O_MS : O_MP) + so * 8 + h;
            mlstm_unit(F.lds, QA, KA, Z, GP, HA, sample ? MPR + b * SSEQ : b * SEQ, sample ? 1 : SEQ / 64, sample ? SSEQ : 64, h, vs, C0, n0, m0, Co, no, mo);
        } else {
            const int b = idx >> 5, h = (idx >> 1) & 15, vs = idx & 1;
            const size_t so = sample ? (size_t)l * NSB + b : (size_t)l * NB + b;
            const float* S0 = sample ? F.in[6] + (so * 16 + h) * 16384 : nullptr; float* So = F.out + (sample ? O_SS : O_SP) + (so * 16 + h) * 16384;
            hgrn_unit(F.lds, QB, KB, Z, E1, E2, HB, sample ? MPR + b * SSEQ : b * SEQ, sample ? 1 : SEQ / 64, sample ? SSEQ : 64, h, vs, sample ? NB * 64 + b : b * 64, S0, So);
        }
        __syncthreads();
    }
}

constexpr int NPH_LAYER = 10, NPHASES = 1 + DEPTH * NPH_LAYER + 1;
struct Args { const float* in[26]; float* out; unsigned char* ws; int ph_lo, ph_hi; };
static_assert(sizeof(Args) == 26 * 8 + 8 + 8 + 8, "Args has no padding");

__global__ void __launch_bounds__(512, 2) trunk_fwd(Args args) {
    extern __shared__ __attribute__((aligned(16))) unsigned char lds_raw[];
    Ctx F;
    F.lds = (LAS unsigned char*)lds_raw; F.ws = args.ws; F.in = args.in; F.out = args.out;
    F.tid = threadIdx.x; F.lane = F.tid & 63; F.wave = __builtin_amdgcn_readfirstlane(F.tid >> 6); F.G = gridDim.x; F.bid = blockIdx.x;
    volatile LAS unsigned* MISC = (volatile LAS unsigned*)(F.lds + MISC_OFF);
    if (F.tid < 64) MISC[F.tid] = 0u;
    __syncthreads();
    gu32* ctl = (gu32*)(F.ws + WS_CTL);
#if MK_PER_PHASE
#define GRID_BAR() do { } while (0)
#else
    XcdBarrier bar = xcd_barrier_post((unsigned*)(ctl + CW_BAR), MISC + 8);
#define GRID_BAR() xcd_barrier(bar)
#endif
#define LAUNDER() do { unsigned char* w_ = args.ws; float* o_ = args.out; int b_ = blockIdx.x, g_ = gridDim.x; asm volatile("" : "+s"(w_), "+s"(o_), "+s"(b_), "+s"(g_)); F.ws = w_; F.out = o_; F.bid = b_; F.G = g_; } while (0)
    const int lo = args.ph_lo, hi = args.ph_hi;
#ifndef PH_MASK
#define PH_MASK 0xFFFFu
#endif
#define IN(k) (lo <= (k) && (k) < hi)
#define EN(j) ((PH_MASK >> (j)) & 1u)
#ifndef DUP_MASK
#define DUP_MASK 0x0u
#endif
#define DUP(j) ((int)((DUP_MASK >> (j)) & 1u))
#define BOTH(k) (IN(k) && IN((k) + 1))
    if (EN(10) && IN(0)) { for (int rep_ = 0; rep_ <= DUP(10); ++rep_) { LAUNDER(); p0_prologue(F); if (rep_ < DUP(10) || BOTH(0)) GRID_BAR(); } }
    for (int l = 0; l < DEPTH; ++l) {
        const int pb = 1 + NPH_LAYER * l;
        { int t_ = threadIdx.x; asm volatile("" : "+v"(t_)); F.tid = t_; F.lane = t_ & 63; F.wave = __builtin_amdgcn_readfirstlane(t_ >> 6); }
        { unsigned char* w_ = args.ws; float* o_ = args.out; asm volatile("" : "+s"(w_), "+s"(o_)); F.ws = w_; F.out = o_; }
        unsigned char* wl = F.ws + WS_W + (size_t)l * W_LAYER;
        const float* modl = (const float*)(F.ws + WS_MOD) + (size_t)l * 12 * MODW;
        if (EN(0) && IN(pb + 0)) { for (int rep_ = 0; rep_ <= DUP(0); ++rep_) { LAUNDER(); norm_phase(F, F.in[11] + (size_t)l * D, modl, 0, D, l == 0 ? F.in[0] : (const float*)(F.ws + WS_X)); if (rep_ < DUP(0) || BOTH(pb + 0)) GRID_BAR(); } }
        if (EN(1) && IN(pb + 1)) { for (int rep_ = 0; rep_ <= DUP(1); ++rep_) { LAUNDER();
            pg8::Gemm gm{(const pg8::bf16_t*)(F.ws + WS_H), (const pg8::bf16_t*)(wl + W_WIN), MP, NINP, D}; pg8::SplitOrder S; S.init(MPR, NINP, D, 1, F.G, F.bid);
            pg8::EpiZ E{(pg8::bf16_t*)(F.ws + WS_Z), (const float*)(F.ws + WS_BIN) + (size_t)l * NINP, (float*)(F.ws + WS_G)};
            pg8::gemm_phase<pg8::EpiZ, pg8::SplitOrder, true, true>(F.lds + RING_OFF, gm, S, E);
            if (rep_ < DUP(1) || BOTH(pb + 1)) GRID_BAR();
        } }
        if (EN(2) && IN(pb + 2)) { for (int rep_ = 0; rep_ <= DUP(2); ++rep_) { LAUNDER(); prep_phase(F, l); if (rep_ < DUP(2) || BOTH(pb + 2)) GRID_BAR(); } }
        if (EN(3) && IN(pb + 3)) { for (int rep_ = 0; rep_ <= DUP(3); ++rep_) { LAUNDER(); scan_phase(F, l); if (rep_ < DUP(3) || BOTH(pb + 3)) GRID_BAR(); } }
        if (EN(4) && IN(pb + 4)) { for (int rep_ = 0; rep_ <= DUP(4); ++rep_) { LAUNDER(); headnorm_phase(F, l); if (rep_ < DUP(4) || BOTH(pb + 4)) GRID_BAR(); } }
        if (EN(5) && IN(pb + 5)) { for (int rep_ = 0; rep_ <= DUP(5); ++rep_) { LAUNDER();
            { pg8::Gemm gm{(const pg8::bf16_t*)(F.ws + WS_KA), (const pg8::bf16_t*)(wl + W_WBB), MP, D, D}; pg8::SplitOrder S; S.init(MPR, D, D, 1, F.G, F.bid);
              pg8::EpiGateTmp E{(const pg8::bf16_t*)(F.ws + WS_Z) + ZGB, (float*)(F.ws + WS_HA)};
              pg8::gemm_phase<pg8::EpiGateTmp, pg8::SplitOrder, true, true>(F.lds + RING_OFF, gm, S, E); }
            VM_WAIT(); __syncthreads();
            { pg8::Gemm gm{(const pg8::bf16_t*)(F.ws + WS_QA), (const pg8::bf16_t*)(wl + W_WBA), MP, D, D}; pg8::SplitOrder S; S.init(MPR, D, D, 1, F.G, F.bid);
              pg8::EpiMerge E{(const pg8::bf16_t*)(F.ws + WS_Z) + ZGA, (const float*)(F.ws + WS_HA), (pg8::bf16_t*)(F.ws + WS_QB)};
              pg8::gemm_phase<pg8::EpiMerge, pg8::SplitOrder, true, true>(F.lds + RING_OFF, gm, S, E); }
            if (rep_ < DUP(5) || BOTH(pb + 5)) GRID_BAR();
        } }
        if (EN(6) && IN(pb + 6)) { for (int rep_ = 0; rep_ <= DUP(6); ++rep_) { LAUNDER();
            pg8::Gemm gm{(const pg8::bf16_t*)(F.ws + WS_QB), (const pg8::bf16_t*)(wl + W_WO), MP, D, D}; pg8::SplitOrder S; S.init(MPR, D, D, 4, F.G, F.bid);
            pg8::EpiResid E{(float*)(F.ws + (rep_ < DUP(6) ? WS_HB : WS_X)), modl + 2 * D, l == 0 ? F.in[0] : (const float*)(F.ws + WS_X)};
            pg8::gemm_phase<pg8::EpiResid, pg8::SplitOrder, true, true>(F.lds + RING_OFF, gm, S, E);
            if (rep_ < DUP(6) || BOTH(pb + 6)) GRID_BAR();
        } }
        if (EN(7) && IN(pb + 7)) { for (int rep_ = 0; rep_ <= DUP(7); ++rep_) { LAUNDER(); norm_phase(F, F.in[12] + (size_t)l * D, modl, 3 * D, 4 * D, (const float*)(F.ws + WS_X)); if (rep_ < DUP(7) || BOTH(pb + 7)) GRID_BAR(); } }
        if (EN(8) && IN(pb + 8)) { for (int rep_ = 0; rep_ <= DUP(8); ++rep_) { LAUNDER();
            pg8::Gemm gm{(const pg8::bf16_t*)(F.ws + WS_H), (const pg8::bf16_t*)(wl + W_WUP), MP, DFF, D}; pg8::SplitOrder S; S.init(MPR, DFF, D, 1, F.G, F.bid);
            pg8::EpiRelu2 E{(pg8::bf16_t*)(F.ws + WS_Z), DFF};
            pg8::gemm_phase<pg8::EpiRelu2, pg8::SplitOrder, true, true>(F.lds + RING_OFF, gm, S, E);
            if (rep_ < DUP(8) || BOTH(pb + 8)) GRID_BAR();
        } }
        if (EN(9) && IN(pb + 9)) { for (int rep_ = 0; rep_ <= DUP(9); ++rep_) { LAUNDER();
            pg8::Gemm gm{(const pg8::bf16_t*)(F.ws + WS_Z), (const pg8::bf16_t*)(wl + W_WDN), MP, D, DFF}; pg8::SplitOrder S; S.init(MPR, D, DFF, 16, F.G, F.bid, 4);
            pg8::EpiResid E{(float*)(F.ws + (rep_ < DUP(9) ? WS_HB : WS_X)), modl + 5 * D, (const float*)(F.ws + WS_X)};
            pg8::gemm_phase<pg8::EpiResid, pg8::SplitOrder, true, true>(F.lds + RING_OFF, gm, S, E);
            if (rep_ < DUP(9) || BOTH(pb + 9)) GRID_BAR();
        } }
    }
    if (EN(11) && IN(NPHASES - 1)) final_norm_phase(F);
#undef IN
#undef BOTH
}

extern "C" void kernel_launch(void* const* d_in, const int* in_sizes, int n_in, void* d_out, int out_size, void* d_ws, size_t ws_size, hipStream_t stream) {
    static int grid = 0;
    if (grid == 0) {
        if (n_in != 26 || (size_t)out_size != O_END || ws_size < WS_END) { fprintf(stderr, "kernel_launch: shape mismatch: n_in %d out %d (want %zu) ws %zu (want %zu)\n", n_in, out_size, (size_t)O_END, ws_size, (size_t)WS_END); grid = -1; return; }
        int dev = 0, cus = 0, per_cu = 0;
        if (hipGetDevice(&dev) != hipSuccess || hipDeviceGetAttribute(&cus, hipDeviceAttributeMultiprocessorCount, dev) != hipSuccess) { grid = -1; return; }
        if (hipFuncSetAttribute((const void*)trunk_fwd, hipFuncAttributeMaxDynamicSharedMemorySize, LDS_BYTES) != hipSuccess) { fprintf(stderr, "kernel_launch: hipFuncSetAttribute failed\n"); grid = -1; return; }
        if (hipOccupancyMaxActiveBlocksPerMultiprocessor(&per_cu, (const void*)trunk_fwd, 512, LDS_BYTES) != hipSuccess || per_cu < 1) fprintf(stderr, "kernel_launch: occupancy query says %d\n", per_cu);
        (void)hipGetLastError();
        grid = cus;
    }
    if (grid < 0) return;
    (void)in_sizes;
    if (hipMemsetAsync((char*)d_ws + WS_CTL, 0, CTL_ZERO_BYTES, stream) != hipSuccess) { fprintf(stderr, "kernel_launch: memset failed\n"); return; }
    Args a{};
    for (int i = 0; i < 26; ++i) a.in[i] = (const float*)d_in[i];
    a.out = (float*)d_out; a.ws = (unsigned char*)d_ws;
#if MK_PER_PHASE
    for (int p = 0; p < NPHASES; ++p) { a.ph_lo = p; a.ph_hi = p + 1; hipLaunchKernelGGL(trunk_fwd, dim3(grid), dim3(512), LDS_BYTES, stream, a); }
#else
    a.ph_lo = 0; a.ph_hi = NPHASES;
    hipLaunchKernelGGL(trunk_fwd, dim3(grid), dim3(512), LDS_BYTES, stream, a);
#endif
    const hipError_t le = hipPeekAtLastError();
    if (le != hipSuccess) fprintf(stderr, "kernel_launch: launch failed: %s\n", hipGetErrorName(le));
}
```

Measured before the change: 14.36 ms.

## Prefetch rows in elementwise phases, defer weight conversion, and restructure conv/HGRN prep

Software-prefetches the next row's data in the norm, head-norm, conv and HGRN-prep loops so global loads overlap with compute. Splits the gate-chain, conv and HGRN prep work into separate persistent loops, shrinks conv row blocks from 16 to 8 rows, and uses register-held halo rows. When the grid has 256 blocks, weight conversion for later layers is deferred to idle blocks during the recurrence phase instead of all being done up front. Also switches bf16 packing to the hardware convert instruction, lowers the GEMM group-M parameter to 4, and replaces full syncthreads with lighter LDS barriers. These add register pressure and rely on the deferred conversion finishing before the next layer's GEMM.

New measurement: 13.95 ms. 1.03x faster.

```diff
diff --git a/kernel.hip b/kernel.hip
--- a/kernel.hip
+++ b/kernel.hip
@@ -34,7 +34,7 @@
 
 struct SplitOrder {
     int nM, nN, nwg, G, c, S, ntK, wgm;
-    __device__ __forceinline__ void init(int Mfull, int N, int K, int S_, int G_, int c_, int wgm_ = WGM) { nM = Mfull / BM; nN = N / BM; nwg = nM * nN; G = G_; c = c_; S = S_; ntK = K / BK; wgm = wgm_; }
+    __device__ __forceinline__ void init(int Mfull, int N, int K, int S_, int G_, int c_, int wgm_ = 4) { nM = Mfull / BM; nN = N / BM; nwg = nM * nN; G = G_; c = c_; S = S_; ntK = K / BK; wgm = wgm_; }
     __device__ __forceinline__ bool next(int i, Unit& u) const {
         const long L = (long)i * G + c; const bool full = L < nwg; const int j = full ? 0 : (int)(L - nwg);
         if (!full && j >= nN * S) return false;
@@ -393,6 +393,7 @@
     for (int o = 1; o < 64; o <<= 1) v += __shfl_xor(v, o);
     return v;
 }
+#define LBAR() do { asm volatile("s_waitcnt lgkmcnt(0)" ::: "memory"); __builtin_amdgcn_s_barrier(); asm volatile("" ::: "memory"); } while (0)
 DI unsigned cvtpk(float lo, float hi) { unsigned r; asm volatile("v_cvt_pk_bf16_f32 %0, %1, %2" : "=v"(r) : "v"(lo), "v"(hi)); return r; }
 DI float logsig(float x) { return fminf(x, 0.f) - __logf(1.0f + __expf(-fabsf(x))); }
 #define XB_TMO      128
@@ -496,6 +497,25 @@
     LDS_WAIT(); asm volatile("" ::: "memory");
 }
 
+DI void p0_convert_weights(const Ctx& F, int l0, int l1, int w, int nw) {
+    LAS float* scr = (LAS float*)(F.lds + F.wave * 16640);
+    constexpr int IL = 32 * (NINP / 64) + 3 * 32 * 32 + 32 * 128 + 128 * 32;
+    const int first = l0 * IL, NIT = l1 * IL;
+    f32x4 va[16], vb[16]; TItem ta, tb;
+    int it = first + w;
+    if (it < NIT) { p0_item_decode(F, it, ta); p0_item_load(ta, F.lane, va); }
+    while (it < NIT) {
+        const int itn = it + nw;
+        if (itn < NIT) { p0_item_decode(F, itn, tb); p0_item_load(tb, F.lane, vb); }
+        p0_item_store(ta, F.lane, va, scr);
+        it = itn; if (it >= NIT) break;
+        const int itn2 = it + nw;
+        if (itn2 < NIT) { p0_item_decode(F, itn2, ta); p0_item_load(ta, F.lane, va); }
+        p0_item_store(tb, F.lane, vb, scr);
+        it = itn2;
+    }
+}
+
 DI void p0_prologue(const Ctx& F) {
     const float* const* in = F.in;
     const int gw = F.bid * 8 + F.wave, NGW = F.G * 8;
@@ -530,23 +550,7 @@
             }
         }
     }
-    {
-        LAS float* scr = (LAS float*)(F.lds + F.wave * 16640);
-        constexpr int IL = 32 * (NINP / 64) + 3 * 32 * 32 + 32 * 128 + 128 * 32, NIT = DEPTH * IL;
-        f32x4 va[16], vb[16]; TItem ta, tb;
-        int it = gw;
-        if (it < NIT) { p0_item_decode(F, it, ta); p0_item_load(ta, F.lane, va); }
-        while (it < NIT) {
-            const int itn = it + NGW;
-            if (itn < NIT) { p0_item_decode(F, itn, tb); p0_item_load(tb, F.lane, vb); }
-            p0_item_store(ta, F.lane, va, scr);
-            it = itn; if (it >= NIT) break;
-            const int itn2 = it + NGW;
-            if (itn2 < NIT) { p0_item_decode(F, itn2, ta); p0_item_load(ta, F.lane, va); }
-            p0_item_store(tb, F.lane, vb, scr);
-            it = itn2;
-        }
-    }
+    p0_convert_weights(F, 0, F.G == 256 ? 1 : DEPTH, gw, NGW);
     {
         f32x4* Xs = (f32x4*)(F.ws + WS_X) + (size_t)MPR * D / 4; const f32x4* xs = (const f32x4*)in[1];
         for (size_t i = gt; i < (size_t)MS * D / 4; i += NGT) Xs[i] = xs[i];
@@ -573,18 +577,26 @@
 DI void norm_phase(const Ctx& F, const float* gain, const float* modl  , int sh_off, int sc_off, const float* Xp  ) {
     const int gw = F.bid * 8 + F.wave, NGW = F.G * 8;
     const float* X = (const float*)(F.ws + WS_X); bf16* H = (bf16*)(F.ws + WS_H);
-    for (int row = gw; row < M; row += NGW) {
-        const GAS f32x4* xr = (const GAS f32x4*)((row < MPR ? Xp : X) + (size_t)row * D) + F.lane;
-        f32x4 v[8]; float ss = 0.f;
-#pragma unroll
-        for (int j = 0; j < 8; ++j) { v[j] = xr[64 * j]; ss += (v[j].x * v[j].x + v[j].y * v[j].y) + (v[j].z * v[j].z + v[j].w * v[j].w); }
+    f32x4 v[8], nv[8];
+#define NM_LOAD(row_, V_) do { const GAS f32x4* xr_ = (const GAS f32x4*)(((row_) < MPR ? Xp : X) + (size_t)(row_) * D) + F.lane; _Pragma("unroll") for (int j = 0; j < 8; ++j) V_[j] = xr_[64 * j]; } while (0)
+    int row = gw;
+    if (row < M) NM_LOAD(row, v);
+    for (; row < M; row += NGW) {
+        const int nrow = row + NGW;
+        if (nrow < M) NM_LOAD(nrow, nv);
+        float ss = 0.f;
+#pragma unroll
+        for (int j = 0; j < 8; ++j) ss += (v[j].x * v[j].x + v[j].y * v[j].y) + (v[j].z * v[j].z + v[j].w * v[j].w);
         const float rs = rsqrtf(wave_sum(ss) * (1.0f / D) + EPS);
         const float* mb = modl + (size_t)row_batch(row) * MODW;
         GAS u32x2* o8 = (GAS u32x2*)(H + (size_t)row * D) + F.lane;
 #pragma unroll
         for (int j = 0; j < 8; ++j) { const int c = 4 * F.lane + 256 * j; const f32x4 g = *(const f32x4*)(gain + c), sc = *(const f32x4*)(mb + sc_off + c), sh = *(const f32x4*)(mb + sh_off + c);
-            const f32x4 y = (v[j] * rs) * g * (sc + 1.0f) + sh; u32x2 w; w.x = pk2(y.x, y.y); w.y = pk2(y.z, y.w); o8[64 * j] = w; }
-    }
+            const f32x4 y = (v[j] * rs) * g * (sc + 1.0f) + sh; u32x2 w; w.x = cvtpk(y.x, y.y); w.y = cvtpk(y.z, y.w); o8[64 * j] = w; }
+#pragma unroll
+        for (int j = 0; j < 8; ++j) v[j] = nv[j];
+    }
+#undef NM_LOAD
 }
 DI void final_norm_phase(const Ctx& F) {
     const int gw = F.bid * 8 + F.wave, NGW = F.G * 8;
@@ -606,79 +618,95 @@
     bf16* QA = (bf16*)(F.ws + WS_QA); bf16* KA = (bf16*)(F.ws + WS_KA); bf16* QB = (bf16*)(F.ws + WS_QB); bf16* KB = (bf16*)(F.ws + WS_KB);
     float* E1 = (float*)(F.ws + WS_E1); float* E2 = (float*)(F.ws + WS_E2);
     const float* LB = (const float*)(F.ws + WS_LB) + l * 2048;
-    constexpr int NGC = 12, NCONV = M / 16, NHG = NCHUNKS * 8;
+    constexpr int NGC = 12, CR = 8, NCONV = M / CR, NHG = NCHUNKS * 8;
     const float* G = (const float*)(F.ws + WS_G); float* GP = (float*)(F.ws + WS_GP);
-    const bool chainblk = F.bid < NGC && F.G > 2 * NGC;
-    const int it_step = F.G > 2 * NGC ? (chainblk ? NGC + NCONV + NHG : F.G - NGC) : F.G;
-    for (int it0 = F.bid; it0 < NGC + NCONV + NHG; it0 += it_step) {
-        if (it0 < NGC) {
-            const int chain = it0 * 8 + F.wave, lane = F.lane;
-            const bool sample = chain >= 32; const int cc = sample ? chain - 32 : chain, b = cc >> 3, h = cc & 7;
-            const int row0 = sample ? MPR + b * SSEQ : b * SEQ, nchunk = sample ? 1 : SEQ / 64, Tv = sample ? SSEQ : 64;
-            float m_prev = sample ? F.in[5][((size_t)l * NSB + b) * 8 + h] : 0.f;
-            for (int c = 0; c < nchunk; ++c) {
-                const int r0 = row0 + 64 * c;
-                const float igv = lane < Tv ? G[(size_t)(r0 + lane) * 16 + h] : -1e30f; const float lfv = lane < Tv ? logsig(G[(size_t)(r0 + lane) * 16 + 8 + h]) : 0.f;
-                float bc = lfv;
-#pragma unroll
-                for (int o = 1; o < 64; o <<= 1) { const float y = __shfl_up(bc, o); if (lane >= o) bc += y; }
-                float gm = igv - bc;
-#pragma unroll
-                for (int o = 1; o < 64; o <<= 1) { const float y = __shfl_up(gm, o); if (lane >= o) gm = fmaxf(gm, y); }
-                const float mt = bc + fmaxf(gm, m_prev);
-                const float winter = __expf(bc + m_prev - mt), enm = __expf(-mt);
-                const float m_last = __shfl(mt, 63), b_last = __shfl(bc, 63);
-                const float wlast = __expf(b_last - bc + igv - m_last);
-                if (lane < Tv) { float* gp = GP + ((size_t)(r0 + lane) * 8 + h) * 8; *(f32x4*)gp = (f32x4){bc - mt, igv - bc, winter, enm}; *(f32x4*)(gp + 4) = (f32x4){wlast, mt, 0.f, 0.f}; }
-                m_prev = m_last;
-            }
-            continue;
-        }
-        const int it = it0 - NGC;
-        if (it < NCONV) {
-            const int r0 = it * 16, c0 = 8 * F.tid; const bool sample = r0 >= MPR;
-            const int t0 = sample ? 0 : (r0 & (SEQ - 1)); const int bs = sample ? (r0 - MPR) >> 4 : (r0 >> 12);
-            float w[4][8], cb[8];
-#pragma unroll
-            for (int j = 0; j < 4; ++j) { const f32x4 a = *(const f32x4*)(F.in[15] + ((size_t)l * 4 + j) * 4096 + c0), b = *(const f32x4*)(F.in[15] + ((size_t)l * 4 + j) * 4096 + c0 + 4);
-                w[j][0] = a.x; w[j][1] = a.y; w[j][2] = a.z; w[j][3] = a.w; w[j][4] = b.x; w[j][5] = b.y; w[j][6] = b.z; w[j][7] = b.w; }
-            { const f32x4 a = *(const f32x4*)(F.in[16] + (size_t)l * 4096 + c0), b = *(const f32x4*)(F.in[16] + (size_t)l * 4096 + c0 + 4);
-                cb[0] = a.x; cb[1] = a.y; cb[2] = a.z; cb[3] = a.w; cb[4] = b.x; cb[5] = b.y; cb[6] = b.z; cb[7] = b.w; }
+    const bool split = F.G > 2 * NGC;
+    if (F.bid < NGC) {
+        const int chain = F.bid * 8 + F.wave, lane = F.lane;
+        const bool sample = chain >= 32; const int cc = sample ? chain - 32 : chain, b = cc >> 3, h = cc & 7;
+        const int row0 = sample ? MPR + b * SSEQ : b * SEQ, nchunk = sample ? 1 : SEQ / 64, Tv = sample ? SSEQ : 64;
+        float m_prev = sample ? F.in[5][((size_t)l * NSB + b) * 8 + h] : 0.f;
+        float nig = lane < Tv ? G[(size_t)(row0 + lane) * 16 + h] : -1e30f, nfg = lane < Tv ? G[(size_t)(row0 + lane) * 16 + 8 + h] : 0.f;
+        for (int c = 0; c < nchunk; ++c) {
+            const int r0 = row0 + 64 * c; const float igv = nig, fgv = nfg;
+            if (c + 1 < nchunk) { nig = G[(size_t)(r0 + 64 + lane) * 16 + h]; nfg = G[(size_t)(r0 + 64 + lane) * 16 + 8 + h]; }
+            const float lfv = lane < Tv ? logsig(fgv) : 0.f;
+            float bc = lfv;
+#pragma unroll
+            for (int o = 1; o < 64; o <<= 1) { const float y = __shfl_up(bc, o); if (lane >= o) bc += y; }
+            float gm = igv - bc;
+#pragma unroll
+            for (int o = 1; o < 64; o <<= 1) { const float y = __shfl_up(gm, o); if (lane >= o) gm = fmaxf(gm, y); }
+            const float mt = bc + fmaxf(gm, m_prev);
+            const float winter = __expf(bc + m_prev - mt), enm = __expf(-mt);
+            const float m_last = __shfl(mt, 63), b_last = __shfl(bc, 63);
+            const float wlast = __expf(b_last - bc + igv - m_last);
+            if (lane < Tv) { float* gp = GP + ((size_t)(r0 + lane) * 8 + h) * 8; *(f32x4*)gp = (f32x4){bc - mt, igv - bc, winter, enm}; *(f32x4*)(gp + 4) = (f32x4){wlast, mt, 0.f, 0.f}; }
+            m_prev = m_last;
+        }
+        if (split) return;
+    }
+    const int nb = split ? F.G - NGC : F.G, me = split ? F.bid - NGC : F.bid;
+    {
+        const int c0 = 8 * F.tid;
+        float w[4][8], cb[8];
+#pragma unroll
+        for (int j = 0; j < 4; ++j) { const f32x4 a = *(const f32x4*)(F.in[15] + ((size_t)l * 4 + j) * 4096 + c0), b = *(const f32x4*)(F.in[15] + ((size_t)l * 4 + j) * 4096 + c0 + 4);
+            w[j][0] = a.x; w[j][1] = a.y; w[j][2] = a.z; w[j][3] = a.w; w[j][4] = b.x; w[j][5] = b.y; w[j][6] = b.z; w[j][7] = b.w; }
+        { const f32x4 a = *(const f32x4*)(F.in[16] + (size_t)l * 4096 + c0), b = *(const f32x4*)(F.in[16] + (size_t)l * 4096 + c0 + 4);
+            cb[0] = a.x; cb[1] = a.y; cb[2] = a.z; cb[3] = a.w; cb[4] = b.x; cb[5] = b.y; cb[6] = b.z; cb[7] = b.w; }
+        u32x4 cur[CR + 3], nxt[CR + 3];
+#define CV_LOAD(it_, V_) do { const int r0_ = (it_) * CR; const bool hist_ = (r0_ >= MPR) ? (((r0_ - MPR) & (SSEQ - 1)) != 0) : ((r0_ & (SEQ - 1)) != 0); \
+        _Pragma("unroll") for (int j = 0; j < CR + 3; ++j) V_[j] = (j >= 3 || hist_) ? *(const GAS u32x4*)(Z + (size_t)(r0_ - 3 + j) * NINP + c0) : (u32x4){0u, 0u, 0u, 0u}; } while (0)
+        int it = me;
+        if (it < NCONV) CV_LOAD(it, cur);
+        for (; it < NCONV; it += nb) {
+            const int itn = it + nb;
+            if (itn < NCONV) CV_LOAD(itn, nxt);
+            const int r0 = it * CR; const bool sample = r0 >= MPR;
+            const int t0 = sample ? ((r0 - MPR) & (SSEQ - 1)) : (r0 & (SEQ - 1)); const int bs = sample ? (r0 - MPR) >> 4 : (r0 >> 12);
             float z0[8], z1[8], z2[8];
-            if (t0 == 0) {
-                if (sample) { const float* cc = F.in[2] + (((size_t)l * NSB + bs) * 3) * 4096 + c0;
-#pragma unroll
-                    for (int e = 0; e < 8; ++e) { z0[e] = cc[e]; z1[e] = cc[4096 + e]; z2[e] = cc[8192 + e]; } }
-                else {
-#pragma unroll
-                    for (int e = 0; e < 8; ++e) { z0[e] = 0.f; z1[e] = 0.f; z2[e] = 0.f; } }
-            } else {
-                pg8::unpack8(*(const u32x4*)(Z + (size_t)(r0 - 3) * NINP + c0), z0); pg8::unpack8(*(const u32x4*)(Z + (size_t)(r0 - 2) * NINP + c0), z1); pg8::unpack8(*(const u32x4*)(Z + (size_t)(r0 - 1) * NINP + c0), z2);
-            }
-            const bool last = sample || (t0 + 16 == SEQ);
+            if (t0 == 0 && sample) { const float* cc = F.in[2] + (((size_t)l * NSB + bs) * 3) * 4096 + c0;
+#pragma unroll
+                for (int e = 0; e < 8; ++e) { z0[e] = cc[e]; z1[e] = cc[4096 + e]; z2[e] = cc[8192 + e]; } }
+            else { pg8::unpack8(cur[0], z0); pg8::unpack8(cur[1], z1); pg8::unpack8(cur[2], z2); }
+            const bool last = sample ? (t0 + CR == SSEQ) : (t0 + CR == SEQ);
             float* cout = F.out + (sample ? O_CONVS + (((size_t)l * NSB + bs) * 3) * 4096 : O_CONVP + (((size_t)l * NB + bs) * 3) * 4096) + c0;
 #pragma unroll
-            for (int rr = 0; rr < 16; ++rr) {
-                float z3[8]; pg8::unpack8(*(const u32x4*)(Z + (size_t)(r0 + rr) * NINP + c0), z3);
+            for (int rr = 0; rr < CR; ++rr) {
+                float z3[8]; pg8::unpack8(cur[3 + rr], z3);
                 float y[8];
 #pragma unroll
                 for (int e = 0; e < 8; ++e) { const float a = cb[e] + w[0][e] * z0[e] + w[1][e] * z1[e] + w[2][e] * z2[e] + w[3][e] * z3[e]; y[e] = a * sigm(a); }
-                if (c0 < 2048) { u32x4 o; o.x = pk2(y[0], y[1]); o.y = pk2(y[2], y[3]); o.z = pk2(y[4], y[5]); o.w = pk2(y[6], y[7]); *(u32x4*)(QA + (size_t)(r0 + rr) * D + c0) = o; }
-                else { u32x4 o; o.x = pk2(y[0] * 0.0625f, y[1] * 0.0625f); o.y = pk2(y[2] * 0.0625f, y[3] * 0.0625f); o.z = pk2(y[4] * 0.0625f, y[5] * 0.0625f); o.w = pk2(y[6] * 0.0625f, y[7] * 0.0625f);
-                    *(u32x4*)(KA + (size_t)(r0 + rr) * D + (c0 - 2048)) = o; }
-                if (last && rr >= 13) { float* cp = cout + (size_t)(rr - 13) * 4096; *(f32x4*)cp = (f32x4){z3[0], z3[1], z3[2], z3[3]}; *(f32x4*)(cp + 4) = (f32x4){z3[4], z3[5], z3[6], z3[7]}; }
+                if (c0 < 2048) { u32x4 o; o.x = cvtpk(y[0], y[1]); o.y = cvtpk(y[2], y[3]); o.z = cvtpk(y[4], y[5]); o.w = cvtpk(y[6], y[7]); *(GAS u32x4*)(QA + (size_t)(r0 + rr) * D + c0) = o; }
+                else { u32x4 o; o.x = cvtpk(y[0] * 0.0625f, y[1] * 0.0625f); o.y = cvtpk(y[2] * 0.0625f, y[3] * 0.0625f); o.z = cvtpk(y[4] * 0.0625f, y[5] * 0.0625f); o.w = cvtpk(y[6] * 0.0625f, y[7] * 0.0625f);
+                    *(GAS u32x4*)(KA + (size_t)(r0 + rr) * D + (c0 - 2048)) = o; }
+                if (last && rr >= CR - 3) { float* cp = cout + (size_t)(rr - (CR - 3)) * 4096; *(f32x4*)cp = (f32x4){z3[0], z3[1], z3[2], z3[3]}; *(f32x4*)(cp + 4) = (f32x4){z3[4], z3[5], z3[6], z3[7]}; }
 #pragma unroll
                 for (int e = 0; e < 8; ++e) { z0[e] = z1[e]; z1[e] = z2[e]; z2[e] = z3[e]; }
             }
-        } else {
-            const int hi = it - NCONV, ci = hi >> 3, cbase = (hi & 7) * 256, d = F.tid & 255, hf = F.tid >> 8;
+#pragma unroll
+            for (int j = 0; j < CR + 3; ++j) cur[j] = nxt[j];
+        }
+#undef CV_LOAD
+    }
+    {
+        const int d = F.tid & 255, hf = F.tid >> 8;
+        LAS unsigned char* FBs = F.lds; LAS unsigned char* QBs = F.lds + 32768; LAS float* xch = (LAS float*)(F.lds + 65536);
+        u32x4 pf[4], pq[4];
+#define HG_LOAD(hi_) do { const int ci_ = (hi_) >> 3, cb_ = ((hi_) & 7) * 256; const bool sm_ = ci_ >= NB * 64; const int r0_ = sm_ ? MPR + (ci_ - NB * 64) * 16 : ci_ * 64, Tv_ = sm_ ? 16 : 64; \
+        _Pragma("unroll") for (int i = 0; i < 4; ++i) { const int idx = F.tid + 512 * i, rr = idx >> 5, sg = idx & 31; \
+            if (rr < Tv_) { pf[i] = *(const GAS u32x4*)(Z + (size_t)(r0_ + rr) * NINP + ZFB + cb_ + 8 * sg); pq[i] = *(const GAS u32x4*)(Z + (size_t)(r0_ + rr) * NINP + ZQB + cb_ + 8 * sg); } } } while (0)
+        int hi = (me + 56) % nb;
+        if (hi < NHG) HG_LOAD(hi);
+        for (; hi < NHG; hi += nb) {
+            const int ci = hi >> 3, cbase = (hi & 7) * 256;
             const bool sample = ci >= NB * 64; const int r0 = sample ? MPR + (ci - NB * 64) * 16 : ci * 64; const int Tv = sample ? 16 : 64;
-            LAS unsigned char* FBs = F.lds; LAS unsigned char* QBs = F.lds + 32768; LAS float* xch = (LAS float*)(F.lds + 65536);
 #pragma unroll
             for (int i = 0; i < 4; ++i) { const int idx = F.tid + 512 * i, rr = idx >> 5, sg = idx & 31;
-                if (rr < Tv) { *(LAS u32x4*)(FBs + rr * 512 + sg * 16) = *(const GAS u32x4*)(Z + (size_t)(r0 + rr) * NINP + ZFB + cbase + 8 * sg);
-                               *(LAS u32x4*)(QBs + rr * 512 + sg * 16) = *(const GAS u32x4*)(Z + (size_t)(r0 + rr) * NINP + ZQB + cbase + 8 * sg); } }
-            __syncthreads();
+                if (rr < Tv) { *(LAS u32x4*)(FBs + rr * 512 + sg * 16) = pf[i]; *(LAS u32x4*)(QBs + rr * 512 + sg * 16) = pq[i]; } }
+            LBAR();
+            if (hi + nb < NHG) HG_LOAD(hi + nb);
             const float lb = LB[cbase + d], oml = 1.0f - lb;
             float bc[32]; float run = 0.f;
 #pragma unroll
@@ -686,7 +714,7 @@
                 if (t < Tv) { const float fb = fminf(fmaxf(bf2f(*(const LAS unsigned short*)(FBs + t * 512 + d * 2)), -30.f), 30.f); const float f = lb + oml * __builtin_amdgcn_rcpf(1.0f + __expf(-fb)); run += fmaxf(__logf(f), -60.0f); }
                 bc[i] = run; }
             if (hf == 0) xch[d] = run;
-            __syncthreads();
+            LBAR();
             const float base = hf ? xch[d] : 0.f; const float bR = hf ? base : run;
             if (hf) { E1[(size_t)ci * 2048 + cbase + d] = __expf(bR); E2[(size_t)ci * 2048 + cbase + d] = __expf(run); }
 #pragma unroll
@@ -694,14 +722,15 @@
                 if (t < Tv) { const float fb = fminf(fmaxf(bf2f(*(const LAS unsigned short*)(FBs + t * 512 + d * 2)), -30.f), 30.f), qv = bf2f(*(const LAS unsigned short*)(QBs + t * 512 + d * 2));
                     const float e = __expf(-fb), s = __builtin_amdgcn_rcpf(1.0f + e), bt = base + bc[i];
                     const float q = qv * sigm(qv) * __expf(bt - bR), k = oml * e * s * __expf(bR - bt);
-                    *(LAS unsigned short*)(QBs + t * 512 + d * 2) = (unsigned short)f2bf(q); *(LAS unsigned short*)(FBs + t * 512 + d * 2) = (unsigned short)f2bf(k); } }
-            __syncthreads();
+                    *(LAS unsigned short*)(QBs + t * 512 + d * 2) = (unsigned short)(cvtpk(q, q) & 0xffffu); *(LAS unsigned short*)(FBs + t * 512 + d * 2) = (unsigned short)(cvtpk(k, k) & 0xffffu); } }
+            LBAR();
 #pragma unroll
             for (int i = 0; i < 4; ++i) { const int idx = F.tid + 512 * i, rr = idx >> 5, sg = idx & 31;
                 if (rr < Tv) { *(GAS u32x4*)(QB + (size_t)(r0 + rr) * D + cbase + 8 * sg) = *(const LAS u32x4*)(QBs + rr * 512 + sg * 16);
                                *(GAS u32x4*)(KB + (size_t)(r0 + rr) * D + cbase + 8 * sg) = *(const LAS u32x4*)(FBs + rr * 512 + sg * 16); } }
-            __syncthreads();
-        }
+            LBAR();
+        }
+#undef HG_LOAD
     }
 }
 
@@ -710,12 +739,15 @@
     const bf16* Z = (const bf16*)(F.ws + WS_Z); const bf16* HA = (const bf16*)(F.ws + WS_HA); const bf16* HB = (const bf16*)(F.ws + WS_HB);
     bf16* YA = (bf16*)(F.ws + WS_QA); bf16* YB = (bf16*)(F.ws + WS_KA);
     const float* ga = F.in[17] + (size_t)l * 2048; const float* gb = F.in[19] + (size_t)l * 2048;
-    for (int row = gw; row < M; row += NGW) {
-        u32x4 ha[4], hb[4], oa[4], ob[4];
-#pragma unroll
-        for (int j = 0; j < 4; ++j) { const int c = 512 * j + 8 * F.lane;
-            ha[j] = *(const GAS u32x4*)(HA + (size_t)row * D + c); hb[j] = *(const GAS u32x4*)(HB + (size_t)row * D + c);
-            oa[j] = *(const GAS u32x4*)(Z + (size_t)row * NINP + ZOA + c); ob[j] = *(const GAS u32x4*)(Z + (size_t)row * NINP + ZOGB + c); }
+    u32x4 ha[4], hb[4], oa[4], ob[4], na[4], nb[4], noa[4], nob[4];
+#define HN_LOAD(row_, A_, B_, OA_, OB_) do { _Pragma("unroll") for (int j = 0; j < 4; ++j) { const int c_ = 512 * j + 8 * F.lane; \
+        A_[j] = *(const GAS u32x4*)(HA + (size_t)(row_) * D + c_); B_[j] = *(const GAS u32x4*)(HB + (size_t)(row_) * D + c_); \
+        OA_[j] = *(const GAS u32x4*)(Z + (size_t)(row_) * NINP + ZOA + c_); OB_[j] = *(const GAS u32x4*)(Z + (size_t)(row_) * NINP + ZOGB + c_); } } while (0)
+    int row = gw;
+    if (row < M) HN_LOAD(row, ha, hb, oa, ob);
+    for (; row < M; row += NGW) {
+        const int nrow = row + NGW;
+        if (nrow < M) HN_LOAD(nrow, na, nb, noa, nob);
 #pragma unroll
         for (int j = 0; j < 4; ++j) { const int c = 512 * j + 8 * F.lane;
             { float hv[8], ov[8]; pg8::unpack8(ha[j], hv); pg8::unpack8(oa[j], ov); float ss = 0.f;
@@ -726,7 +758,7 @@
               const float rs = rsqrtf(ss * (1.0f / 256.0f) + EPS); const f32x4 g0 = *(const f32x4*)(ga + c), g1 = *(const f32x4*)(ga + c + 4); float y[8];
 #pragma unroll
               for (int e = 0; e < 8; ++e) y[e] = hv[e] * rs * (e < 4 ? g0[e] : g1[e - 4]) * sigm(ov[e]);
-              u32x4 w; w.x = pk2(y[0], y[1]); w.y = pk2(y[2], y[3]); w.z = pk2(y[4], y[5]); w.w = pk2(y[6], y[7]); *(GAS u32x4*)(YA + (size_t)row * D + c) = w; }
+              u32x4 w; w.x = cvtpk(y[0], y[1]); w.y = cvtpk(y[2], y[3]); w.z = cvtpk(y[4], y[5]); w.w = cvtpk(y[6], y[7]); *(GAS u32x4*)(YA + (size_t)row * D + c) = w; }
             { float hv[8], ov[8]; pg8::unpack8(hb[j], hv); pg8::unpack8(ob[j], ov); float ss = 0.f;
 #pragma unroll
               for (int e = 0; e < 8; ++e) ss += hv[e] * hv[e];
@@ -735,9 +767,12 @@
               const float rs = rsqrtf(ss * (1.0f / 128.0f) + EPS); const f32x4 g0 = *(const f32x4*)(gb + c), g1 = *(const f32x4*)(gb + c + 4); float y[8];
 #pragma unroll
               for (int e = 0; e < 8; ++e) y[e] = hv[e] * rs * (e < 4 ? g0[e] : g1[e - 4]) * sigm(ov[e]);
-              u32x4 w; w.x = pk2(y[0], y[1]); w.y = pk2(y[2], y[3]); w.z = pk2(y[4], y[5]); w.w = pk2(y[6], y[7]); *(GAS u32x4*)(YB + (size_t)row * D + c) = w; }
-        }
-    }
+              u32x4 w; w.x = cvtpk(y[0], y[1]); w.y = cvtpk(y[2], y[3]); w.z = cvtpk(y[4], y[5]); w.w = cvtpk(y[6], y[7]); *(GAS u32x4*)(YB + (size_t)row * D + c) = w; }
+        }
+#pragma unroll
+        for (int j = 0; j < 4; ++j) { ha[j] = na[j]; hb[j] = nb[j]; oa[j] = noa[j]; ob[j] = nob[j]; }
+    }
+#undef HN_LOAD
 }
 
 DI bf16x8 frag(const LAS unsigned char* base, int row, int ldb, int kbyte) { return *(const LAS bf16x8*)(base + row * ldb + kbyte); }
@@ -747,7 +782,6 @@
     for (int j = 0; j < 8; ++j) r[j] = (short)p[j * (ldb / 2)];
     return r;
 }
-#define LBAR() do { asm volatile("s_waitcnt lgkmcnt(0)" ::: "memory"); __builtin_amdgcn_s_barrier(); asm volatile("" ::: "memory"); } while (0)
 #ifndef PROBE_ST
 #define PROBE_ST 1
 #endif
@@ -1002,6 +1036,7 @@
         }
         __syncthreads();
     }
+    if (F.G == 256 && l + 1 < DEPTH && F.bid >= 128) p0_convert_weights(F, l + 1, l + 2, (F.bid - 128) * 8 + F.wave, 128 * 8);
 }
 
 constexpr int NPH_LAYER = 10, NPHASES = 1 + DEPTH * NPH_LAYER + 1;
```
